# Optimization experiments

Hardware: AMD Instinct MI355X
Metric: run time of the kernel (lower is better)

## Reference

```python
"""Hybrid decoder layer with parallel head groups (Hymba-style), adaLN-conditioned.

Inputs:  x (BATCH, SEQ, D_MODEL) residual stream, c (BATCH, D_MODEL) per-sequence conditioning,
         plus per-layer parameters stacked on a leading DEPTH axis.
Output:  (BATCH, SEQ, D_MODEL).

Per layer:
  mixer sub-layer : adaLN(RMSNorm(x)) -> one combined input projection whose columns are split into
                    [MoBA q | k | v | RG-LRU x-branch | RG-LRU gate-branch];
                    head group A: width-4 causal depthwise conv -> RG-LRU (associative scan) * gelu(gate)
                    head group B: QK-normed NoPE block-sparse attention with learned top-3 block choice
                    each group RMS-normalised, concatenated, one output projection, adaLN gate, residual.
  channel sub-layer: adaLN(RMSNorm(x)) -> up-projection -> width-3 causal depthwise conv -> SiLU-gated
                    product -> down-projection, adaLN gate, residual.
"""
import jax, jax.numpy as jnp
from jax import lax

D_MODEL = 1024
BATCH = 4
SEQ = 8192
DEPTH = 1

ATTN_HEADS = 8
HEAD_DIM = 64
ATTN_WIDTH = ATTN_HEADS * HEAD_DIM
MOBA_BLOCK = 256
MOBA_TOPK = 3
Q_CHUNK = 32
LRU_WIDTH = D_MODEL - ATTN_WIDTH
LRU_HEADS = 8
LRU_HEAD_DIM = LRU_WIDTH // LRU_HEADS
LRU_CONV = 4
LRU_C = 8.0
N_IN = 3 * ATTN_WIDTH + 2 * LRU_WIDTH
D_FF = 2816
FFN_CONV = 3
N_MOD = 6
EPS = 1e-6


def rmsnorm(x, g):
    xf = x.astype(jnp.float32)
    y = xf * lax.rsqrt(jnp.mean(xf * xf, axis=-1, keepdims=True) + EPS)
    return (y * g.astype(jnp.float32)).astype(x.dtype)


def causal_dwconv(x, w, b):
    K = w.shape[0]
    S = x.shape[1]
    xp = jnp.pad(x, ((0, 0), (K - 1, 0), (0, 0)))
    y = xp[:, 0:S] * w[0]
    for j in range(1, K):
        y = y + xp[:, j:j + S] * w[j]
    return y + b


def rg_lru(xb, w_a, b_a, w_x, b_x, lam):
    B, S, _ = xb.shape
    xh = xb.reshape(B, S, LRU_HEADS, LRU_HEAD_DIM)
    r = jax.nn.sigmoid(jnp.einsum('bshi,hij->bshj', xh, w_a).reshape(B, S, LRU_WIDTH) + b_a)
    i = jax.nn.sigmoid(jnp.einsum('bshi,hij->bshj', xh, w_x).reshape(B, S, LRU_WIDTH) + b_x)
    log_a = -LRU_C * r.astype(jnp.float32) * jax.nn.softplus(-lam.astype(jnp.float32))
    a = jnp.exp(log_a)
    u = jnp.sqrt(-jnp.expm1(2.0 * log_a)) * (i * xb).astype(jnp.float32)

    def combine(left, right):
        a1, b1 = left
        a2, b2 = right
        return a1 * a2, a2 * b1 + b2

    _, h = lax.associative_scan(combine, (a, u), axis=1)
    return h.astype(xb.dtype)


def moba_attention(q, k, v):
    B, S, H, Dh = q.shape
    nb = -(-S // MOBA_BLOCK)
    s_pad = nb * MOBA_BLOCK
    pad = ((0, 0), (0, s_pad - S), (0, 0), (0, 0))
    q, k, v = [jnp.pad(t, pad).transpose(0, 2, 1, 3) for t in (q, k, v)]
    k_blk = k.reshape(B, H, nb, MOBA_BLOCK, Dh)
    v_blk = v.reshape(B, H, nb, MOBA_BLOCK, Dh)
    k_mean = jnp.mean(k_blk.astype(jnp.float32), axis=3)
    gate = jnp.einsum('bhsd,bhnd->bhsn', q.astype(jnp.float32), k_mean)
    q_blk_id = jnp.arange(s_pad) // MOBA_BLOCK
    past = jnp.arange(nb)[None, :] < q_blk_id[:, None]
    gate = jnp.where(past, gate, -jnp.inf)
    n_sel = min(MOBA_TOPK, nb)
    top_v, top_i = lax.top_k(gate, n_sel)
    sel_valid = jnp.isfinite(top_v)
    own = jnp.broadcast_to(q_blk_id[None, None, :, None], (B, H, s_pad, 1)).astype(top_i.dtype)
    blk_idx = jnp.concatenate([top_i, own], axis=-1)
    blk_valid = jnp.concatenate([sel_valid, jnp.ones(own.shape, dtype=bool)], axis=-1)

    nc = s_pad // Q_CHUNK

    def to_chunks(t):
        return jnp.moveaxis(t.reshape(B, H, nc, Q_CHUNK, *t.shape[3:]), 2, 0)

    bi = jnp.arange(B)[:, None, None, None]
    hi = jnp.arange(H)[None, :, None, None]
    offs = jnp.arange(MOBA_BLOCK)
    scale = Dh ** -0.5

    def chunk_attn(args):
        c_idx, qc, idx, valid = args
        kg = k_blk[bi, hi, idx]
        vg = v_blk[bi, hi, idx]
        s = jnp.einsum('bhqd,bhqnkd->bhqnk', qc, kg).astype(jnp.float32) * scale
        q_pos = c_idx * Q_CHUNK + jnp.arange(Q_CHUNK)
        k_pos = idx[..., None] * MOBA_BLOCK + offs
        mask = valid[..., None] & (k_pos <= q_pos[:, None, None])
        s = jnp.where(mask, s, -jnp.inf)
        p = jax.nn.softmax(s.reshape(B, H, Q_CHUNK, -1), axis=-1).reshape(s.shape)
        return jnp.einsum('bhqnk,bhqnkd->bhqd', p.astype(vg.dtype), vg)

    out = lax.map(chunk_attn, (jnp.arange(nc), to_chunks(q), to_chunks(blk_idx), to_chunks(blk_valid)))
    out = jnp.moveaxis(out, 0, 2).reshape(B, H, s_pad, Dh)[:, :, :S]
    return out.transpose(0, 2, 1, 3).reshape(B, S, H * Dh)


def setup_inputs(seed: int = 0) -> dict:
    key = jax.random.key(seed)
    ks = jax.random.split(key, 24)
    f32 = jnp.float32
    nrm = lambda k, shape, s: jax.random.normal(k, shape, f32) * s
    gain = lambda k, shape: 1.0 + 0.02 * jax.random.normal(k, shape, f32)
    u = jax.random.uniform(ks[14], (DEPTH, LRU_WIDTH), f32, 0.9, 0.999)
    a_base = u ** (1.0 / LRU_C)
    lru_lambda = jnp.log(a_base) - jnp.log1p(-a_base)
    return {
        "x": jax.random.normal(ks[0], (BATCH, SEQ, D_MODEL), f32),
        "c": jax.random.normal(ks[1], (BATCH, D_MODEL), f32),
        "w_ada": nrm(ks[2], (DEPTH, D_MODEL, N_MOD * D_MODEL), 0.5 * D_MODEL ** -0.5),
        "b_ada": nrm(ks[3], (DEPTH, N_MOD * D_MODEL), 0.02),
        "norm1_g": gain(ks[4], (DEPTH, D_MODEL)),
        "w_in": nrm(ks[5], (DEPTH, D_MODEL, N_IN), D_MODEL ** -0.5),
        "q_norm_g": gain(ks[6], (DEPTH, HEAD_DIM)),
        "k_norm_g": gain(ks[7], (DEPTH, HEAD_DIM)),
        "lru_conv_w": nrm(ks[8], (DEPTH, LRU_CONV, LRU_WIDTH), LRU_CONV ** -0.5),
        "lru_conv_b": nrm(ks[9], (DEPTH, LRU_WIDTH), 0.02),
        "lru_wa": nrm(ks[10], (DEPTH, LRU_HEADS, LRU_HEAD_DIM, LRU_HEAD_DIM), LRU_HEAD_DIM ** -0.5),
        "lru_ba": nrm(ks[11], (DEPTH, LRU_WIDTH), 0.02),
        "lru_wx": nrm(ks[12], (DEPTH, LRU_HEADS, LRU_HEAD_DIM, LRU_HEAD_DIM), LRU_HEAD_DIM ** -0.5),
        "lru_bx": nrm(ks[13], (DEPTH, LRU_WIDTH), 0.02),
        "lru_lambda": lru_lambda,
        "lru_out_g": gain(ks[15], (DEPTH, LRU_WIDTH)),
        "attn_out_g": gain(ks[16], (DEPTH, ATTN_WIDTH)),
        "w_out": nrm(ks[17], (DEPTH, D_MODEL, D_MODEL), D_MODEL ** -0.5),
        "norm2_g": gain(ks[18], (DEPTH, D_MODEL)),
        "w_up": nrm(ks[19], (DEPTH, D_MODEL, 2 * D_FF), D_MODEL ** -0.5),
        "ffn_conv_w": nrm(ks[20], (DEPTH, FFN_CONV, 2 * D_FF), FFN_CONV ** -0.5),
        "ffn_conv_b": nrm(ks[21], (DEPTH, 2 * D_FF), 0.02),
        "w_down": nrm(ks[22], (DEPTH, D_FF, D_MODEL), D_FF ** -0.5),
    }


def reference(x, c, w_ada, b_ada, norm1_g, w_in, q_norm_g, k_norm_g, lru_conv_w, lru_conv_b,
              lru_wa, lru_ba, lru_wx, lru_bx, lru_lambda, lru_out_g, attn_out_g, w_out,
              norm2_g, w_up, ffn_conv_w, ffn_conv_b, w_down):
    B, S, D = x.shape
    for l in range(DEPTH):
        mod = (c @ w_ada[l] + b_ada[l])[:, None, :]
        sh1, sc1, g1, sh2, sc2, g2 = jnp.split(mod, N_MOD, axis=-1)

        h = rmsnorm(x, norm1_g[l]) * (1.0 + sc1) + sh1
        z = h @ w_in[l]
        q, k, v, xr, gr = jnp.split(
            z, [ATTN_WIDTH, 2 * ATTN_WIDTH, 3 * ATTN_WIDTH, 3 * ATTN_WIDTH + LRU_WIDTH], axis=-1)
        q = rmsnorm(q.reshape(B, S, ATTN_HEADS, HEAD_DIM), q_norm_g[l])
        k = rmsnorm(k.reshape(B, S, ATTN_HEADS, HEAD_DIM), k_norm_g[l])
        v = v.reshape(B, S, ATTN_HEADS, HEAD_DIM)
        attn = moba_attention(q, k, v)
        xr = causal_dwconv(xr, lru_conv_w[l], lru_conv_b[l])
        lru = rg_lru(xr, lru_wa[l], lru_ba[l], lru_wx[l], lru_bx[l], lru_lambda[l]) * jax.nn.gelu(gr)
        mix = jnp.concatenate([rmsnorm(lru, lru_out_g[l]), rmsnorm(attn, attn_out_g[l])], axis=-1)
        x = x + g1 * (mix @ w_out[l])

        h2 = rmsnorm(x, norm2_g[l]) * (1.0 + sc2) + sh2
        up = causal_dwconv(h2 @ w_up[l], ffn_conv_w[l], ffn_conv_b[l])
        gate, val = jnp.split(up, 2, axis=-1)
        x = x + g2 * ((jax.nn.silu(gate) * val) @ w_down[l])
    return x
```

## Files before the change

### kernel.hip

```cpp
#include <hip/hip_runtime.h>
#include <cstdio>
#include <cstdint>

#define GAS __attribute__((address_space(1)))
#define LAS __attribute__((address_space(3)))
typedef unsigned short u16;
typedef short s16x8 __attribute__((ext_vector_type(8)));
typedef _Float16 f16x8 __attribute__((ext_vector_type(8)));
typedef __bf16 bf16x8_t __attribute__((ext_vector_type(8)));
typedef float f32x2 __attribute__((ext_vector_type(2)));
typedef float f32x4 __attribute__((ext_vector_type(4)));
typedef float f32x16 __attribute__((ext_vector_type(16)));
typedef unsigned u32x4 __attribute__((ext_vector_type(4)));
typedef unsigned u32x2 __attribute__((ext_vector_type(2)));
typedef GAS unsigned gu32;
#define RLX_AGENT __ATOMIC_RELAXED, __HIP_MEMORY_SCOPE_AGENT

constexpr int D_MODEL = 1024, BATCH = 4, SEQ = 8192, M_TOK = BATCH * SEQ;
constexpr int N_IN = 2560, D_FF = 2816, N_UP = 2 * D_FF, N_MOD = 6 * D_MODEL;
constexpr int NHEAD = 8, HD = 64, AW = 512, NBLK = 32, BLK = 256;
constexpr float EPS = 1e-6f;
constexpr float LOG2E = 1.4426950408889634f;

__device__ __forceinline__ unsigned cvt_pk_bf16(float lo, float hi) { unsigned r; asm volatile("v_cvt_pk_bf16_f32 %0, %1, %2" : "=v"(r) : "v"(lo), "v"(hi)); return r; }
__device__ __forceinline__ unsigned cvt_pk_f16(float lo, float hi) {
    const _Float16 a = (_Float16)lo, b = (_Float16)hi;
    return (unsigned)__builtin_bit_cast(unsigned short, a) | ((unsigned)__builtin_bit_cast(unsigned short, b) << 16);
}
__device__ __forceinline__ float bf_lo(unsigned w) { return __builtin_bit_cast(float, w << 16); }
__device__ __forceinline__ float bf_hi(unsigned w) { return __builtin_bit_cast(float, w & 0xffff0000u); }
__device__ __forceinline__ float sigmoidf_(float v) { return __builtin_amdgcn_rcpf(1.0f + __builtin_amdgcn_exp2f(-v * LOG2E)); }
__device__ __forceinline__ float gelu_tanh(float v) { const float y = 0.7978845608028654f * (v + 0.044715f * v * v * v); return v * sigmoidf_(2.0f * y); }
__device__ __forceinline__ float wave_sum(float v) {
#pragma unroll
    for (int o = 1; o < 64; o <<= 1) v += __shfl_xor(v, o);
    return v;
}

namespace pg8 {
constexpr int BM = 256, BK = 64, HALF = 128, HTB = HALF * BK * 2, STAGE_BYTES = 8 * HTB, NXCD = 8, WGM = 8;
__host__ __device__ __forceinline__ int lds_byte(int r, int c) { const int st = (r >> 4) * 2 + (c >> 5), rr = r & 15, cc = c & 31, ob = rr * 64 + cc * 2; return st * 1024 + (ob ^ (((ob >> 9) & 1) << 5)); }
__host__ __device__ __forceinline__ void stage_rc(int b, int& R, int& C) { const int st = b / 1024, sb = b % 1024, swz = sb ^ (((sb >> 9) & 1) << 5); R = (st >> 1) * 16 + swz / 64; C = (st & 1) * 32 + (swz % 64) / 2; }
__host__ __device__ __forceinline__ int perm32(int rho) { const int n = rho >> 4, i = rho & 15; return 8 * (i >> 2) + 4 * n + (i & 3); }

struct Unit { int pm, pn; };
struct Gemm { const u16* A; const u16* Bt; int M, N, K; };

struct StaticOrder {
    int nM, nN, nwg, G, c;
    __host__ __device__ __forceinline__ void init(int M, int N, int G_, int c_) { nM = M / BM; nN = N / BM; nwg = nM * nN; G = G_; c = c_; }
    __host__ __device__ __forceinline__ bool next(int i, Unit& u) const {
        const long L = (long)i * G + c; if (L >= nwg) return false;
        int wgid = (int)L; { const int q = nwg / NXCD, r = nwg % NXCD, xcd = wgid % NXCD, off = wgid / NXCD; wgid = (xcd < r ? xcd * (q + 1) : r * (q + 1) + (xcd - r) * q) + off; }
        const int nig = WGM * nN, gid = wgid / nig, fm = gid * WGM, gsz = (nM - fm) < WGM ? (nM - fm) : WGM;
        u.pm = fm + ((wgid % nig) % gsz); u.pn = (wgid % nig) / gsz; return true;
    }
    __device__ __forceinline__ void a_ready(const Unit&) const {}
    __device__ __forceinline__ void done(const Unit&) const {}
};

template <bool F16> __device__ __forceinline__ f32x4 mfma16(s16x8 a, s16x8 b, f32x4 c) {
    if constexpr (F16) return __builtin_amdgcn_mfma_f32_16x16x32_f16(__builtin_bit_cast(f16x8, a), __builtin_bit_cast(f16x8, b), c, 0, 0, 0);
    else return __builtin_amdgcn_mfma_f32_16x16x32_bf16(__builtin_bit_cast(bf16x8_t, a), __builtin_bit_cast(bf16x8_t, b), c, 0, 0, 0);
}

template <class Epi, class Sched, bool ALIGN_EPI, bool SP2, bool F16>
__device__ __forceinline__ void gemm_phase(LAS unsigned char* lds, const Gemm g, const Sched& S, const Epi& E) {
    int tid_ = threadIdx.x; asm volatile("" : "+v"(tid_));
    const int tid = tid_, wid = __builtin_amdgcn_readfirstlane(tid >> 6), lane = tid & 63, wr = wid >> 2, wc = wid & 3, fr = lane & 15, fq = lane >> 4;
    const int K = g.K, nt = K / BK;
    unsigned voffA, voffB;
    { int R, C; stage_rc(tid * 16, R, C); const int Rb = Epi::PERM ? ((R & ~31) + perm32(R & 31)) : R;
        voffA = (unsigned)(R * K + C) * 2u; voffB = (unsigned)(Rb * K + C) * 2u; }
    const unsigned rstep64 = (unsigned)(64 * K * 2);
    const size_t kstep = (size_t)(BK * 2);
    const size_t hstep = (size_t)HALF * K * 2;
    const size_t tstep = 2 * hstep;
    const unsigned ldsw = (unsigned)wid * 1024u;
    const int aoff = lds_byte(wr * 64 + fr, fq * 8), boff = lds_byte(wc * 32 + fr, fq * 8);
#define PG8_SA(b, h) (((b) * 2 + (h)) * HTB)
#define PG8_SB(b, h) ((4 + (b) * 2 + (h)) * HTB)
#define PG8_STAGE(bufoff, gbase, voff) do { _Pragma("unroll") for (int _i = 0; _i < 2; ++_i) \
        __builtin_amdgcn_global_load_lds((const unsigned*)((const char*)(gbase) + _i * rstep64 + (voff)), (LAS unsigned*)(lds + (bufoff) + ldsw + _i * 8192), 16, 0, 0); } while (0)
#define PG8_LDA(dst, b, h) do { _Pragma("unroll") for (int m = 0; m < 4; ++m) _Pragma("unroll") for (int k = 0; k < 2; ++k) dst[m][k] = *(const LAS s16x8*)(lds + PG8_SA(b, h) + aoff + m * 2048 + k * 1024); } while (0)
#define PG8_LDB(dst, b, h) do { _Pragma("unroll") for (int n = 0; n < 2; ++n) _Pragma("unroll") for (int k = 0; k < 2; ++k) dst[n][k] = *(const LAS s16x8*)(lds + PG8_SB(b, h) + boff + n * 2048 + k * 1024); } while (0)
#define PG8_MMA(ai, bj, At, Bt) do { __builtin_amdgcn_s_setprio(1); _Pragma("unroll") for (int m = 0; m < 4; ++m) _Pragma("unroll") for (int n = 0; n < 2; ++n) _Pragma("unroll") for (int k = 0; k < 2; ++k) \
        acc[ai][bj][m][n] = mfma16<F16>(Bt[n][k], At[m][k], acc[ai][bj][m][n]); __builtin_amdgcn_s_setprio(0); } while (0)
#define PG8_WAIT_V(n) asm volatile("s_waitcnt vmcnt(" #n ")" ::: "memory")
#define PG8_WAIT_L(n) asm volatile("s_waitcnt lgkmcnt(" #n ")" ::: "memory")
#define PG8_BAR __builtin_amdgcn_s_barrier()
#define PG8_SCHED __builtin_amdgcn_sched_barrier(0)
    Unit cur, nxt; int ui = 0;
    if (!S.next(0, cur)) return;
    f32x4 acc[2][2][4][2];
#pragma unroll
    for (int a = 0; a < 2; ++a)
#pragma unroll
        for (int b = 0; b < 2; ++b)
#pragma unroll
            for (int m = 0; m < 4; ++m)
#pragma unroll
                for (int n = 0; n < 2; ++n) acc[a][b][m][n] = (f32x4){0.f, 0.f, 0.f, 0.f};
    s16x8 At[4][2], B0[2][2], B1[2][2];
    const char* cA = (const char*)g.A + (size_t)cur.pm * tstep; const char* cB = (const char*)g.Bt + (size_t)cur.pn * tstep;
    S.a_ready(cur);
    if constexpr (SP2) {
        PG8_STAGE(PG8_SB(0, 0), cB, voffB); PG8_STAGE(PG8_SB(0, 1), cB + hstep, voffB); PG8_STAGE(PG8_SA(0, 0), cA, voffA); PG8_STAGE(PG8_SA(0, 1), cA + hstep, voffA);
        if (wr == 1) PG8_BAR;
        PG8_WAIT_V(2); PG8_BAR;
        PG8_STAGE(PG8_SB(1, 0), cB + kstep, voffB); PG8_STAGE(PG8_SA(1, 0), cA + kstep, voffA); PG8_STAGE(PG8_SB(1, 1), cB + hstep + kstep, voffB);
        PG8_WAIT_V(6); PG8_BAR;
    } else {
        PG8_STAGE(PG8_SB(0, 0), cB, voffB); PG8_STAGE(PG8_SA(0, 0), cA, voffA); PG8_STAGE(PG8_SB(0, 1), cB + hstep, voffB); PG8_STAGE(PG8_SA(0, 1), cA + hstep, voffA);
        if (wr == 1) PG8_BAR;
        PG8_WAIT_V(4); PG8_BAR;
        PG8_STAGE(PG8_SB(1, 0), cB + kstep, voffB); PG8_STAGE(PG8_SA(1, 0), cA + kstep, voffA); PG8_STAGE(PG8_SB(1, 1), cB + hstep + kstep, voffB);
        PG8_WAIT_V(6); PG8_BAR;
    }
    for (;;) {
        const bool has_next = S.next(ui + 1, nxt);
        const char* nA = has_next ? (const char*)g.A + (size_t)nxt.pm * tstep : cA; const char* nB = has_next ? (const char*)g.Bt + (size_t)nxt.pn * tstep : cB;
        for (int t = 0; t < nt; t += 2) {
            const bool last = (t == nt - 2);
            const char* a1 = cA + (size_t)(t + 1) * kstep;
            const char* a2 = last ? nA : cA + (size_t)(t + 2) * kstep; const char* b2 = last ? nB : cB + (size_t)(t + 2) * kstep;
            const char* a3 = a2 + kstep; const char* b3 = b2 + kstep;
            if (last && has_next) S.a_ready(nxt);
            if constexpr (SP2) {
            PG8_LDB(B0, 0, 0); PG8_LDB(B1, 0, 1); PG8_SCHED; PG8_LDA(At, 0, 0); PG8_STAGE(PG8_SA(1, 1), a1 + hstep, voffA);
            PG8_WAIT_V(8); PG8_WAIT_L(0); PG8_BAR; PG8_MMA(0, 0, At, B0); PG8_MMA(0, 1, At, B1); PG8_BAR; PG8_SCHED;
            PG8_LDA(At, 0, 1); PG8_STAGE(PG8_SB(0, 0), b2, voffB); PG8_STAGE(PG8_SB(0, 1), b2 + hstep, voffB); PG8_STAGE(PG8_SA(0, 0), a2, voffA);
            PG8_WAIT_V(8); PG8_WAIT_L(0); PG8_BAR; PG8_MMA(1, 0, At, B0); PG8_MMA(1, 1, At, B1); PG8_BAR; PG8_SCHED;
            PG8_LDB(B0, 1, 0); PG8_LDB(B1, 1, 1); PG8_SCHED; PG8_LDA(At, 1, 0); PG8_STAGE(PG8_SA(0, 1), a2 + hstep, voffA);
            PG8_WAIT_V(8); PG8_WAIT_L(0); PG8_BAR; PG8_MMA(0, 0, At, B0); PG8_MMA(0, 1, At, B1); PG8_BAR; PG8_SCHED;
            PG8_LDA(At, 1, 1); PG8_STAGE(PG8_SB(1, 0), b3, voffB); PG8_STAGE(PG8_SB(1, 1), b3 + hstep, voffB); PG8_STAGE(PG8_SA(1, 0), a3, voffA);
            PG8_WAIT_V(8); PG8_WAIT_L(0); PG8_BAR; PG8_MMA(1, 0, At, B0); PG8_MMA(1, 1, At, B1); PG8_BAR; PG8_SCHED;
            } else {
            PG8_LDB(B0, 0, 0); PG8_SCHED; PG8_LDA(At, 0, 0); PG8_STAGE(PG8_SA(1, 1), a1 + hstep, voffA);
            PG8_WAIT_L(8); PG8_BAR; PG8_WAIT_L(0); PG8_MMA(0, 0, At, B0); PG8_BAR; PG8_SCHED;
            PG8_LDB(B1, 0, 1); PG8_STAGE(PG8_SB(0, 0), b2, voffB);
            PG8_BAR; PG8_WAIT_L(0); PG8_MMA(0, 1, At, B1); PG8_BAR;
            PG8_LDA(At, 0, 1); PG8_STAGE(PG8_SA(0, 0), a2, voffA);
            PG8_BAR; PG8_WAIT_L(0); PG8_MMA(1, 0, At, B0); PG8_BAR; PG8_SCHED;
            PG8_STAGE(PG8_SB(0, 1), b2 + hstep, voffB);
            PG8_WAIT_V(6); PG8_BAR; PG8_MMA(1, 1, At, B1); PG8_BAR;
            PG8_LDB(B0, 1, 0); PG8_SCHED; PG8_LDA(At, 1, 0); PG8_STAGE(PG8_SA(0, 1), a2 + hstep, voffA);
            PG8_WAIT_L(8); PG8_BAR; PG8_WAIT_L(0); PG8_MMA(0, 0, At, B0); PG8_BAR; PG8_SCHED;
            PG8_LDB(B1, 1, 1); PG8_STAGE(PG8_SB(1, 0), b3, voffB);
            PG8_BAR; PG8_WAIT_L(0); PG8_MMA(0, 1, At, B1); PG8_BAR;
            PG8_LDA(At, 1, 1); PG8_STAGE(PG8_SA(1, 0), a3, voffA);
            PG8_BAR; PG8_WAIT_L(0); PG8_MMA(1, 0, At, B0); PG8_BAR; PG8_SCHED;
            PG8_STAGE(PG8_SB(1, 1), b3 + hstep, voffB);
            PG8_WAIT_V(6); PG8_BAR; PG8_MMA(1, 1, At, B1); PG8_BAR;
            }
        }
        if constexpr (ALIGN_EPI) { if (wr == 0) PG8_BAR; }
        E(acc, cur, wr, wc, fr, fq); S.done(cur);
        if (!has_next) break;
#pragma unroll
        for (int a = 0; a < 2; ++a)
#pragma unroll
            for (int b = 0; b < 2; ++b)
#pragma unroll
                for (int m = 0; m < 4; ++m)
#pragma unroll
                    for (int n = 0; n < 2; ++n) acc[a][b][m][n] = (f32x4){0.f, 0.f, 0.f, 0.f};
        cur = nxt; cA = nA; cB = nB; ++ui;
        if constexpr (ALIGN_EPI) { if (wr == 1) PG8_BAR; }
    }
    PG8_WAIT_V(0);
    if constexpr (!ALIGN_EPI) { if (wr == 0) PG8_BAR; }
    PG8_BAR;
#undef PG8_SA
#undef PG8_SB
#undef PG8_STAGE
#undef PG8_LDA
#undef PG8_LDB
#undef PG8_MMA
#undef PG8_WAIT_V
#undef PG8_WAIT_L
#undef PG8_BAR
#undef PG8_SCHED
}

struct EpiBf16 {
    static constexpr bool PERM = true;
    u16* O; int ldc;
    __device__ __forceinline__ void operator()(const f32x4 (&acc)[2][2][4][2], const Unit& u, int wr, int wc, int fr, int fq) const {
        const int row0 = u.pm * BM + wr * 64 + fr; const int col0 = u.pn * BM + wc * 32 + 8 * fq;
#pragma unroll
        for (int ai = 0; ai < 2; ++ai)
#pragma unroll
            for (int m = 0; m < 4; ++m) { u16* rowp = O + (size_t)(row0 + ai * HALF + m * 16) * ldc + col0;
#pragma unroll
                for (int bj = 0; bj < 2; ++bj) { const f32x4 v0 = acc[ai][bj][m][0], v1 = acc[ai][bj][m][1];
                    u32x4 w; w.x = cvt_pk_bf16(v0[0], v0[1]); w.y = cvt_pk_bf16(v0[2], v0[3]); w.z = cvt_pk_bf16(v1[0], v1[1]); w.w = cvt_pk_bf16(v1[2], v1[3]);
                    *(u32x4*)(rowp + bj * HALF) = w; } }
    }
};
struct EpiResid {
    static constexpr bool PERM = false;
    const float* base; float* out; const float* gate;
    __device__ __forceinline__ void operator()(const f32x4 (&acc)[2][2][4][2], const Unit& u, int wr, int wc, int fr, int fq) const {
        const int row0 = u.pm * BM + wr * 64 + fr, col0 = u.pn * BM + wc * 32 + 4 * fq;
        const int b = (u.pm * BM) / SEQ;
        f32x4 gv[2][2];
#pragma unroll
        for (int bj = 0; bj < 2; ++bj)
#pragma unroll
            for (int n = 0; n < 2; ++n) gv[bj][n] = *(const f32x4*)(gate + (size_t)b * N_MOD + col0 + bj * HALF + n * 16);
#pragma unroll
        for (int ai = 0; ai < 2; ++ai)
#pragma unroll
            for (int m = 0; m < 4; ++m) { const size_t off = (size_t)(row0 + ai * HALF + m * 16) * D_MODEL + col0;
#pragma unroll
                for (int bj = 0; bj < 2; ++bj)
#pragma unroll
                    for (int n = 0; n < 2; ++n) { const f32x4 bs = *(const f32x4*)(base + off + bj * HALF + n * 16);
                        *(f32x4*)(out + off + bj * HALF + n * 16) = bs + gv[bj][n] * acc[ai][bj][m][n]; } }
    }
};
struct EpiInProj {
    static constexpr bool PERM = true;
    float* QF; u16* KB; u16* VT; u16* XR; u16* GG; float* KM; const float* gq; const float* gk;
    __device__ __forceinline__ void operator()(const f32x4 (&acc)[2][2][4][2], const Unit& u, int wr, int wc, int fr, int fq) const {
        const int type = u.pn >> 1, head = (u.pn & 1) * 4 + wc;
        const int b = (u.pm * BM) / SEQ, blk = u.pm % NBLK;
        const int tok0 = u.pm * BM + wr * 64 + fr;
        const int bh = b * NHEAD + head;
        if (type <= 1) {
            const float* gp = type == 0 ? gq : gk;
            f32x4 gv[2][2];
#pragma unroll
            for (int bj = 0; bj < 2; ++bj)
#pragma unroll
                for (int n = 0; n < 2; ++n) gv[bj][n] = *(const f32x4*)(gp + 32 * bj + 8 * fq + 4 * n);
            f32x4 cs[2][2];
#pragma unroll
            for (int bj = 0; bj < 2; ++bj)
#pragma unroll
                for (int n = 0; n < 2; ++n) cs[bj][n] = (f32x4){0.f, 0.f, 0.f, 0.f};
#pragma unroll
            for (int ai = 0; ai < 2; ++ai)
#pragma unroll
                for (int m = 0; m < 4; ++m) {
                    float ss = 0.f;
#pragma unroll
                    for (int bj = 0; bj < 2; ++bj)
#pragma unroll
                        for (int n = 0; n < 2; ++n) { const f32x4 x = acc[ai][bj][m][n]; ss += (x[0] * x[0] + x[1] * x[1]) + (x[2] * x[2] + x[3] * x[3]); }
                    ss += __shfl_xor(ss, 16); ss += __shfl_xor(ss, 32);
                    const float rstd = 1.0f / sqrtf(ss * (1.0f / 64.0f) + EPS);
                    const int tok = tok0 + ai * HALF + m * 16, s = tok % SEQ;
                    const size_t rowoff = ((size_t)bh * SEQ + s) * HD + 8 * fq;
#pragma unroll
                    for (int bj = 0; bj < 2; ++bj) {
                        const f32x4 v0 = acc[ai][bj][m][0] * rstd * gv[bj][0], v1 = acc[ai][bj][m][1] * rstd * gv[bj][1];
                        if (type == 0) { *(f32x4*)(QF + rowoff + 32 * bj) = v0; *(f32x4*)(QF + rowoff + 32 * bj + 4) = v1; }
                        else { u32x4 w; w.x = cvt_pk_bf16(v0[0], v0[1]); w.y = cvt_pk_bf16(v0[2], v0[3]); w.z = cvt_pk_bf16(v1[0], v1[1]); w.w = cvt_pk_bf16(v1[2], v1[3]);
                            const int kw = s & 255, c8 = 4 * bj + fq;
                            *(u32x4*)(KB + ((size_t)bh * NBLK + blk) * (BLK * HD) + ((((kw >> 5) * 4 + (c8 >> 1)) * 2 + (c8 & 1)) * 32 + (kw & 31)) * 8) = w; cs[bj][0] += v0; cs[bj][1] += v1; }
                    }
                }
            if (type == 1) {
#pragma unroll
                for (int bj = 0; bj < 2; ++bj)
#pragma unroll
                    for (int n = 0; n < 2; ++n)
#pragma unroll
                        for (int i = 0; i < 4; ++i) { float v = cs[bj][n][i]; v += __shfl_xor(v, 1); v += __shfl_xor(v, 2); v += __shfl_xor(v, 4); v += __shfl_xor(v, 8);
                            if (fr == 0) atomicAdd(KM + (((size_t)(b * NBLK + blk) * NHEAD + head) * HD + 32 * bj + 8 * fq + 4 * n + i), v); }
            }
        } else if (type == 2) {
            const int hip = (fr >> 2) & 1, ep = 4 * (fr >> 3) + (fr & 3);
#pragma unroll
            for (int ai = 0; ai < 2; ++ai)
#pragma unroll
                for (int m = 0; m < 4; ++m) { const int kw = ai * HALF + wr * 64 + m * 16 + fr;
#pragma unroll
                    for (int bj = 0; bj < 2; ++bj)
#pragma unroll
                        for (int n = 0; n < 2; ++n) { const f32x4 x = acc[ai][bj][m][n]; const unsigned w0 = cvt_pk_bf16(x[0], x[1]), w1 = cvt_pk_bf16(x[2], x[3]);
                            u16* dst = VT + ((size_t)bh * NBLK + blk) * (BLK * HD) + (((((kw >> 5) * 2 + ((kw >> 4) & 1)) * 2 + bj) * 2 + hip) * 32 + 8 * fq + 4 * n) * 8 + ep;
                            dst[0] = (u16)(w0 & 0xffffu); dst[8] = (u16)(w0 >> 16); dst[16] = (u16)(w1 & 0xffffu); dst[24] = (u16)(w1 >> 16); } }
        } else {
            u16* O = type == 3 ? XR : GG;
#pragma unroll
            for (int ai = 0; ai < 2; ++ai)
#pragma unroll
                for (int m = 0; m < 4; ++m) { const int tok = tok0 + ai * HALF + m * 16; u16* rowp = O + (size_t)tok * AW + head * HD + 8 * fq;
#pragma unroll
                    for (int bj = 0; bj < 2; ++bj) { f32x4 v0 = acc[ai][bj][m][0], v1 = acc[ai][bj][m][1];
                        if (type == 4) {
#pragma unroll
                            for (int i = 0; i < 4; ++i) { v0[i] = gelu_tanh(v0[i]); v1[i] = gelu_tanh(v1[i]); } }
                        u32x4 w; w.x = cvt_pk_bf16(v0[0], v0[1]); w.y = cvt_pk_bf16(v0[2], v0[3]); w.z = cvt_pk_bf16(v1[0], v1[1]); w.w = cvt_pk_bf16(v1[2], v1[3]);
                        *(u32x4*)(rowp + 32 * bj) = w; } }
        }
    }
};

__device__ __forceinline__ float dpp_f(float old, float x, int ctrl) {
    return 0.f; }
#define DPPF(old, x, ctrl) __builtin_bit_cast(float, __builtin_amdgcn_update_dpp(__builtin_bit_cast(int, (float)(old)), __builtin_bit_cast(int, (float)(x)), (ctrl), 0xf, 0xf, false))
struct EpiFFN {
    static constexpr bool PERM = true;
    u16* ACT; float* RAW; const float* cw; const float* cb; LAS float* XB;
    __device__ __forceinline__ void operator()(const f32x4 (&acc)[2][2][4][2], const Unit& u, int wr, int wc, int fr, int fq) const {
        const int f0 = u.pn * 128 + wc * 32 + 8 * fq;
        if (fr >= 14) {
#pragma unroll
            for (int ai = 0; ai < 2; ++ai)
#pragma unroll
                for (int bj = 0; bj < 2; ++bj)
#pragma unroll
                    for (int n = 0; n < 2; ++n) *(LAS f32x4*)(XB + (((((ai * 2 + wr) * 4 + wc) * 2 + (fr - 14)) * 4 + fq) * 16 + (bj * 2 + n) * 4)) = acc[ai][bj][3][n];
        }
        if (wr == 1 && fr >= 14) {
#pragma unroll
            for (int bj = 0; bj < 2; ++bj)
#pragma unroll
                for (int n = 0; n < 2; ++n) *(f32x4*)(RAW + ((size_t)u.pm * 4 + 2 + (fr - 14)) * N_UP + bj * D_FF + f0 + 4 * n) = acc[1][bj][3][n];
        }
        if (wr == 0 && fr < 2) {
#pragma unroll
            for (int bj = 0; bj < 2; ++bj)
#pragma unroll
                for (int n = 0; n < 2; ++n) *(f32x4*)(RAW + ((size_t)u.pm * 4 + fr) * N_UP + bj * D_FF + f0 + 4 * n) = acc[0][bj][0][n];
        }
        asm volatile("s_waitcnt lgkmcnt(0)" ::: "memory"); __builtin_amdgcn_s_barrier(); asm volatile("" ::: "memory");
        unsigned pk[2][4][2][2];
#pragma unroll
        for (int n = 0; n < 2; ++n) {
            const f32x4 wg0 = *(const f32x4*)(cw + f0 + 4 * n), wg1 = *(const f32x4*)(cw + N_UP + f0 + 4 * n), wg2 = *(const f32x4*)(cw + 2 * N_UP + f0 + 4 * n), bg = *(const f32x4*)(cb + f0 + 4 * n);
            const f32x4 wv0 = *(const f32x4*)(cw + D_FF + f0 + 4 * n), wv1 = *(const f32x4*)(cw + N_UP + D_FF + f0 + 4 * n), wv2 = *(const f32x4*)(cw + 2 * N_UP + D_FF + f0 + 4 * n), bv = *(const f32x4*)(cb + D_FF + f0 + 4 * n);
#pragma unroll
            for (int ai = 0; ai < 2; ++ai) {
                const bool hasprev = (wr == 1) || (ai == 1);
                const int src = (wr == 1) ? (ai * 2 + 0) : ((ai - 1) * 2 + 1);
                f32x4 t1g = (f32x4){0.f, 0.f, 0.f, 0.f}, t2g = t1g, t1v = t1g, t2v = t1g;
                if (hasprev) {
                    const LAS float* xb1 = XB + ((((src * 4 + wc) * 2 + 1) * 4 + fq) * 16);
                    const LAS float* xb2 = XB + ((((src * 4 + wc) * 2 + (fr == 0 ? 0 : 1)) * 4 + fq) * 16);
                    t1g = *(const LAS f32x4*)(xb1 + (0 * 2 + n) * 4); t1v = *(const LAS f32x4*)(xb1 + (1 * 2 + n) * 4);
                    t2g = *(const LAS f32x4*)(xb2 + (0 * 2 + n) * 4); t2v = *(const LAS f32x4*)(xb2 + (1 * 2 + n) * 4);
                }
#pragma unroll
                for (int m = 0; m < 4; ++m) {
                    const f32x4 xg = acc[ai][0][m][n], xv = acc[ai][1][m][n];
                    if (m > 0) {
                        const f32x4 pg = acc[ai][0][m - 1][n], pv = acc[ai][1][m - 1][n];
#pragma unroll
                        for (int i = 0; i < 4; ++i) { t1g[i] = DPPF(0.f, pg[i], 0x121); t2g[i] = DPPF(0.f, pg[i], 0x122); t1v[i] = DPPF(0.f, pv[i], 0x121); t2v[i] = DPPF(0.f, pv[i], 0x122); }
                    }
                    float o[4];
#pragma unroll
                    for (int i = 0; i < 4; ++i) {
                        const float g1 = DPPF(t1g[i], xg[i], 0x111), g2 = DPPF(t2g[i], xg[i], 0x112);
                        const float v1 = DPPF(t1v[i], xv[i], 0x111), v2 = DPPF(t2v[i], xv[i], 0x112);
                        const float cg = ((wg0[i] * g2 + wg1[i] * g1) + wg2[i] * xg[i]) + bg[i];
                        const float cv = ((wv0[i] * v2 + wv1[i] * v1) + wv2[i] * xv[i]) + bv[i];
                        o[i] = cg * sigmoidf_(cg) * cv;
                    }
                    pk[ai][m][n][0] = cvt_pk_bf16(o[0], o[1]); pk[ai][m][n][1] = cvt_pk_bf16(o[2], o[3]);
                }
            }
        }
#pragma unroll
        for (int ai = 0; ai < 2; ++ai)
#pragma unroll
            for (int m = 0; m < 4; ++m) {
                const int row = u.pm * BM + ai * HALF + wr * 64 + m * 16 + fr;
                if (!(ai == 0 && m == 0 && wr == 0 && fr < 2)) {
                    u32x4 w; w.x = pk[ai][m][0][0]; w.y = pk[ai][m][0][1]; w.z = pk[ai][m][1][0]; w.w = pk[ai][m][1][1];
                    *(u32x4*)(ACT + (size_t)row * D_FF + f0) = w; }
            }
    }
};
}
#ifndef ATT_DUP
#define ATT_DUP 0
#endif

constexpr size_t MiB = 1u << 20;
constexpr size_t WS_CTL = 0;
constexpr size_t WS_KM = 1 * MiB;
constexpr size_t CTL_ZERO_BYTES = 2 * MiB;
constexpr size_t WS_MOD = 2 * MiB;
constexpr size_t WS_WIN = 3 * MiB;
constexpr size_t WS_WO = 8 * MiB;
constexpr size_t WS_WUP = 10 * MiB;
constexpr size_t WS_WDN = 21 * MiB;
constexpr size_t WS_WA = 27 * MiB;
constexpr size_t WS_WX = 27 * MiB + 65536;
constexpr size_t WS_AGG = 28 * MiB;
constexpr size_t WS_SSQL = 29 * MiB;
constexpr size_t WS_SSQA = 30 * MiB;
constexpr size_t WS_H = 32 * MiB;
constexpr size_t WS_QF = 96 * MiB;
constexpr size_t WS_KB = 160 * MiB;
constexpr size_t WS_VT = 192 * MiB;
constexpr size_t WS_XR = 224 * MiB;
constexpr size_t WS_GG = 256 * MiB;
constexpr size_t WS_ATT = 288 * MiB;
constexpr size_t WS_LRU = 320 * MiB;
constexpr size_t WS_MIX = 352 * MiB;
constexpr size_t WS_RAW = 96 * MiB;
constexpr size_t WS_ACT = 272 * MiB;
constexpr size_t WS_END = 448 * MiB;
constexpr int CW_BAR = 4096;

constexpr int RING_BYTES = 131072;
constexpr int MISC_OFF = 160 * 1024 - 256;
constexpr int XB_OFF = RING_BYTES;
constexpr int CLDS_OFF = RING_BYTES + 4096;
constexpr int LDS_BYTES = 160 * 1024;
constexpr int NT = 512, NWAVES = 8;

#define XB_TMO      128
#define XB_XCNT(j)  (256  + 64 * (j))
#define XB_XSUB(j)  (1280 + 64 * (j))
#define XB_XGEN(j)  (2304 + 64 * (j))
#define XB_TOP      3328
#define XB_TOPGEN   3392
#define XCD_BAR_WORDS 3456
#define XB_SPIN_CAP (1u << 18)
__device__ __forceinline__ unsigned xb_ld(unsigned* p)              { return __hip_atomic_load(p, __ATOMIC_RELAXED, __HIP_MEMORY_SCOPE_AGENT); }
__device__ __forceinline__ unsigned xb_add(unsigned* p, unsigned v) { return __hip_atomic_fetch_add(p, v, __ATOMIC_RELAXED, __HIP_MEMORY_SCOPE_AGENT); }
__device__ __forceinline__ unsigned xb_xcc_id() { return (unsigned)__builtin_amdgcn_s_getreg((3 << 11) | 20) & 0xFu; }
#define XB_SPIN(cond, bar) do { unsigned _sp = 0; while (cond) { __builtin_amdgcn_s_sleep(1); \
    if ((++_sp & 255u) == 0u) { if (xb_ld(&(bar)[XB_TMO])) break; if (_sp > XB_SPIN_CAP) { atomicAdd(&(bar)[XB_TMO], 1u); break; } } } } while (0)
struct XcdBarrier { unsigned* bar; unsigned x; volatile LAS unsigned* st; };
__device__ __forceinline__ XcdBarrier xcd_barrier_post(unsigned* bar, volatile LAS unsigned* st) {
    XcdBarrier b; b.bar = bar; b.x = xb_xcc_id(); b.st = st;
    if (threadIdx.x == 0) (void)xb_add(&bar[XB_XCNT(b.x)], 1u);
    return b;
}
__device__ __forceinline__ void xcd_barrier_complete(unsigned* bar, unsigned x, unsigned& nloc, unsigned& nx) {
    const unsigned G = gridDim.x * gridDim.y * gridDim.z;
    unsigned sum, cnt, mine, sp = 0u;
    for (;;) {
        sum = 0u; cnt = 0u; mine = 0u;
#pragma unroll
        for (unsigned j = 0; j < 16; ++j) { const unsigned c = xb_ld(&bar[XB_XCNT(j)]); sum += c; cnt += (c > 0u) ? 1u : 0u; mine = (j == x) ? c : mine; }
        if (sum == G) break;
        __builtin_amdgcn_s_sleep(1);
        if ((++sp & 255u) == 0u) { if (xb_ld(&bar[XB_TMO])) break; if (sp > XB_SPIN_CAP) { atomicAdd(&bar[XB_TMO], 1u); break; } }
    }
    nloc = mine > 0u ? mine : 1u; nx = cnt > 0u ? cnt : 1u;
}
__device__ __forceinline__ void xcd_barrier(const XcdBarrier& b) {
    asm volatile("s_waitcnt vmcnt(0)" ::: "memory");
    __syncthreads();
    if (threadIdx.x == 0) {
        unsigned* bar = b.bar;
        __builtin_amdgcn_s_waitcnt(0);
        unsigned nloc = b.st[0], nx = b.st[1];
        if (nloc == 0u) { xcd_barrier_complete(bar, b.x, nloc, nx); b.st[0] = nloc; b.st[1] = nx; }
        const unsigned old = xb_add(&bar[XB_XSUB(b.x)], 1u);
        const unsigned gen = old / nloc;
        if (old + 1u == (gen + 1u) * nloc) {
            __builtin_amdgcn_fence(__ATOMIC_RELEASE, "agent");
            asm volatile("s_waitcnt vmcnt(0)" ::: "memory");
            const unsigned og = xb_add(&bar[XB_TOP], 1u);
            const unsigned tg = og / nx;
            if (og + 1u == (tg + 1u) * nx) xb_add(&bar[XB_TOPGEN], 1u);
            else XB_SPIN(xb_ld(&bar[XB_TOPGEN]) == tg, bar);
            __builtin_amdgcn_fence(__ATOMIC_ACQUIRE, "agent");
            xb_add(&bar[XB_XGEN(b.x)], 1u);
            asm volatile("s_waitcnt vmcnt(0)" ::: "memory");
        } else {
            XB_SPIN(xb_ld(&bar[XB_XGEN(b.x)]) == gen, bar);
            __builtin_amdgcn_fence(__ATOMIC_ACQUIRE, "agent");
            asm volatile("s_waitcnt vmcnt(0)" ::: "memory");
        }
    }
    __syncthreads();
}

struct Args { const float* in[23]; float* out; unsigned char* ws; int ph_lo, ph_hi; };
struct Frame {
    LAS unsigned char* lds;
    int tid, lane, wave, vcu, G;
    const Args* pa;
    __device__ __forceinline__ const float* x() const { return pa->in[0]; }
    __device__ __forceinline__ const float* c() const { return pa->in[1]; }
    __device__ __forceinline__ const float* w_ada() const { return pa->in[2]; }
    __device__ __forceinline__ const float* b_ada() const { return pa->in[3]; }
    __device__ __forceinline__ const float* norm1_g() const { return pa->in[4]; }
    __device__ __forceinline__ const float* w_in() const { return pa->in[5]; }
    __device__ __forceinline__ const float* q_norm_g() const { return pa->in[6]; }
    __device__ __forceinline__ const float* k_norm_g() const { return pa->in[7]; }
    __device__ __forceinline__ const float* lru_conv_w() const { return pa->in[8]; }
    __device__ __forceinline__ const float* lru_conv_b() const { return pa->in[9]; }
    __device__ __forceinline__ const float* lru_wa() const { return pa->in[10]; }
    __device__ __forceinline__ const float* lru_ba() const { return pa->in[11]; }
    __device__ __forceinline__ const float* lru_wx() const { return pa->in[12]; }
    __device__ __forceinline__ const float* lru_bx() const { return pa->in[13]; }
    __device__ __forceinline__ const float* lru_lambda() const { return pa->in[14]; }
    __device__ __forceinline__ const float* lru_out_g() const { return pa->in[15]; }
    __device__ __forceinline__ const float* attn_out_g() const { return pa->in[16]; }
    __device__ __forceinline__ const float* w_out() const { return pa->in[17]; }
    __device__ __forceinline__ const float* norm2_g() const { return pa->in[18]; }
    __device__ __forceinline__ const float* w_up() const { return pa->in[19]; }
    __device__ __forceinline__ const float* ffn_conv_w() const { return pa->in[20]; }
    __device__ __forceinline__ const float* ffn_conv_b() const { return pa->in[21]; }
    __device__ __forceinline__ const float* w_down() const { return pa->in[22]; }
    float* out; unsigned char* ws;
};
#define LDS_WAIT() asm volatile("s_waitcnt lgkmcnt(0)" ::: "memory")

template <int MODE>
__device__ __forceinline__ void p0_transpose_item(const float* W, int K, int N, u16* WT, LAS float* scr, int item, int lane) {
    const int nblk = N / 32, kb = item / nblk, nb = item % nblk, k0 = 64 * kb, n0 = 32 * nb;
#pragma unroll 8
    for (int i = 0; i < 32; ++i) { const int kk = 2 * i + (lane >> 5); scr[kk * 33 + (lane & 31)] = W[(size_t)(k0 + kk) * N + n0 + (lane & 31)]; }
    LDS_WAIT(); asm volatile("" ::: "memory");
    const int c = lane & 7;
#pragma unroll
    for (int j = 0; j < 4; ++j) { const int n = (lane >> 3) + 8 * j; const LAS float* s = scr + (8 * c) * 33 + n;
        u32x4 o;
        if (MODE == 1) { o.x = cvt_pk_f16(s[0 * 33], s[1 * 33]); o.y = cvt_pk_f16(s[2 * 33], s[3 * 33]); o.z = cvt_pk_f16(s[4 * 33], s[5 * 33]); o.w = cvt_pk_f16(s[6 * 33], s[7 * 33]); }
        else { o.x = cvt_pk_bf16(s[0 * 33], s[1 * 33]); o.y = cvt_pk_bf16(s[2 * 33], s[3 * 33]); o.z = cvt_pk_bf16(s[4 * 33], s[5 * 33]); o.w = cvt_pk_bf16(s[6 * 33], s[7 * 33]); }
        int nn = n0 + n;
        if (MODE == 1) nn = (nn & ~255) + 128 * ((nn >> 5) & 1) + 32 * ((nn >> 6) & 3) + (nn & 31);
        if (MODE == 2) { const int bj = nn >= D_FF ? 1 : 0, f = nn - bj * D_FF; nn = 256 * (f >> 7) + 128 * bj + (f & 127); }
        *(GAS u32x4*)(WT + (size_t)nn * K + k0 + 8 * c) = o; }
    LDS_WAIT(); asm volatile("" ::: "memory");
}
__device__ __forceinline__ void p0_prologue(Frame& F) {
    unsigned char* wsp = F.ws; asm volatile("" : "+s"(wsp));
    LAS float* cl = (LAS float*)(F.lds + CLDS_OFF);
    for (int i = F.tid; i < BATCH * D_MODEL; i += NT) cl[i] = F.c()[i];
    __syncthreads();
    LAS float* scr = (LAS float*)(F.lds + F.wave * 16384);
    const int gw = F.vcu * NWAVES + F.wave, NGW = F.G * NWAVES;
    constexpr int I_MOD = N_MOD / 64;
    constexpr int I_IN = (D_MODEL / 64) * (N_IN / 32), I_O = (D_MODEL / 64) * (D_MODEL / 32), I_UP = (D_MODEL / 64) * (N_UP / 32), I_DN = (D_FF / 64) * (D_MODEL / 32), I_L = 8 * 2;
    constexpr int NITEMS = I_MOD + I_IN + I_O + I_UP + I_DN + 2 * I_L;
    u16* WinT = (u16*)(wsp + WS_WIN); u16* WoT = (u16*)(wsp + WS_WO); u16* WupT = (u16*)(wsp + WS_WUP); u16* WdT = (u16*)(wsp + WS_WDN);
    u16* WaT = (u16*)(wsp + WS_WA); u16* WxT = (u16*)(wsp + WS_WX);
    float* MOD = (float*)(wsp + WS_MOD);
    for (int it = gw; it < NITEMS; it += NGW) {
        int r = it;
        if (r < I_MOD) {
            const int col = r * 64 + F.lane; float a0 = 0.f, a1 = 0.f, a2 = 0.f, a3 = 0.f;
            const float* wp = F.w_ada() + col;
#pragma unroll 8
            for (int k = 0; k < D_MODEL; ++k) { const float w = wp[(size_t)k * N_MOD];
                a0 += cl[k] * w; a1 += cl[D_MODEL + k] * w; a2 += cl[2 * D_MODEL + k] * w; a3 += cl[3 * D_MODEL + k] * w; }
            const float bb = F.b_ada()[col];
            MOD[col] = a0 + bb; MOD[N_MOD + col] = a1 + bb; MOD[2 * N_MOD + col] = a2 + bb; MOD[3 * N_MOD + col] = a3 + bb;
            continue; }
        r -= I_MOD;
        if (r < I_IN) { p0_transpose_item<1>(F.w_in(), D_MODEL, N_IN, WinT, scr, r, F.lane); continue; } r -= I_IN;
        if (r < I_O) { p0_transpose_item<0>(F.w_out(), D_MODEL, D_MODEL, WoT, scr, r, F.lane); continue; } r -= I_O;
        if (r < I_UP) { p0_transpose_item<2>(F.w_up(), D_MODEL, N_UP, WupT, scr, r, F.lane); continue; } r -= I_UP;
        if (r < I_DN) { p0_transpose_item<0>(F.w_down(), D_FF, D_MODEL, WdT, scr, r, F.lane); continue; } r -= I_DN;
        if (r < I_L) { const int h = r >> 1; p0_transpose_item<0>(F.lru_wa() + h * 4096, 64, 64, WaT + h * 4096, scr, r & 1, F.lane); continue; } r -= I_L;
        { const int h = r >> 1; p0_transpose_item<0>(F.lru_wx() + h * 4096, 64, 64, WxT + h * 4096, scr, r & 1, F.lane); }
    }
}

template <bool F16>
__device__ __forceinline__ void rownorm_phase(Frame& F, const float* X, const float* g, const float* sh, const float* sc, u16* O) {
    const int gw = F.vcu * NWAVES + F.wave, NGW = F.G * NWAVES;
    for (int m = gw; m < M_TOK; m += NGW) {
        const int b = m / SEQ;
        const GAS f32x4* xr = (const GAS f32x4*)(X + (size_t)m * D_MODEL) + F.lane;
        f32x4 v[4]; float s = 0.f;
#pragma unroll
        for (int j = 0; j < 4; ++j) { v[j] = xr[64 * j]; s += (v[j].x * v[j].x + v[j].y * v[j].y) + (v[j].z * v[j].z + v[j].w * v[j].w); }
        const float rstd = 1.0f / sqrtf(wave_sum(s) * (1.0f / D_MODEL) + EPS);
        GAS u32x2* o8 = (GAS u32x2*)(O + (size_t)m * D_MODEL) + F.lane;
#pragma unroll
        for (int j = 0; j < 4; ++j) {
            const int col = 4 * F.lane + 256 * j;
            const f32x4 gv = *(const f32x4*)(g + col), shv = *(const f32x4*)(sh + (size_t)b * N_MOD + col), scv = *(const f32x4*)(sc + (size_t)b * N_MOD + col);
            const f32x4 y = (v[j] * rstd) * gv * (scv + 1.0f) + shv;
            u32x2 w;
            if (F16) { w.x = cvt_pk_f16(y.x, y.y); w.y = cvt_pk_f16(y.z, y.w); } else { w.x = cvt_pk_bf16(y.x, y.y); w.y = cvt_pk_bf16(y.z, y.w); }
            o8[64 * j] = w; }
    }
}

__device__ __forceinline__ int crow(int r, int hi) { return (r & 3) + 8 * (r >> 2) + 4 * hi; }
constexpr int AL_QS = 0, AL_SLOT = 32768, AL_LSL = 131072, AL_LIST = 134144, AL_CNT = 150528, AL_MISC = 150656, AL_KMS = 150912;
__device__ __forceinline__ void attn_tile(const u16* Kp, const u16* Vp, const s16x8 (&qf)[4], int nkt, bool own, int tt, int qidx, int hi, float c1, float c2, f32x16& o0, f32x16& o1, float& lsum) {
#pragma unroll
    for (int r = 0; r < 16; ++r) { o0[r] = 0.f; o1[r] = 0.f; }
    lsum = 0.f;
    s16x8 kc[4], kn[4], vc[4];
#pragma unroll
    for (int s = 0; s < 4; ++s) { kc[s] = *(const GAS s16x8*)(Kp + s * 512); kn[s] = kc[s]; }
#pragma unroll 1
    for (int kt = 0; kt < nkt; ++kt) {
#pragma unroll
        for (int s = 0; s < 4; ++s) vc[s] = *(const GAS s16x8*)(Vp + (kt * 4 + s) * 512);
        if (kt + 1 < nkt) {
#pragma unroll
            for (int s = 0; s < 4; ++s) kn[s] = *(const GAS s16x8*)(Kp + ((kt + 1) * 4 + s) * 512);
        }
        f32x16 p;
#pragma unroll
        for (int r = 0; r < 16; ++r) p[r] = 0.f;
#pragma unroll
        for (int s = 0; s < 4; ++s) p = __builtin_amdgcn_mfma_f32_32x32x16_bf16(__builtin_bit_cast(bf16x8_t, kc[s]), __builtin_bit_cast(bf16x8_t, qf[s]), p, 0, 0, 0);
        const bool diag = own && (kt == tt);
#pragma unroll
        for (int r = 0; r < 16; ++r) { float e = __builtin_amdgcn_exp2f(p[r] * c1 - c2);
            if (diag && (32 * kt + crow(r, hi) > qidx)) e = 0.f;
            p[r] = e; lsum += e; }
#pragma unroll
        for (int s2 = 0; s2 < 2; ++s2) {
            u32x4 pw; pw.x = cvt_pk_bf16(p[8 * s2 + 0], p[8 * s2 + 1]); pw.y = cvt_pk_bf16(p[8 * s2 + 2], p[8 * s2 + 3]); pw.z = cvt_pk_bf16(p[8 * s2 + 4], p[8 * s2 + 5]); pw.w = cvt_pk_bf16(p[8 * s2 + 6], p[8 * s2 + 7]);
            const bf16x8_t pa = __builtin_bit_cast(bf16x8_t, pw);
            o0 = __builtin_amdgcn_mfma_f32_32x32x16_bf16(pa, __builtin_bit_cast(bf16x8_t, vc[2 * s2]), o0, 0, 0, 0);
            o1 = __builtin_amdgcn_mfma_f32_32x32x16_bf16(pa, __builtin_bit_cast(bf16x8_t, vc[2 * s2 + 1]), o1, 0, 0, 0);
        }
#pragma unroll
        for (int s = 0; s < 4; ++s) kc[s] = kn[s];
    }
}
__device__ __forceinline__ void attn_item(Frame& F, int bh, int i, float c1, float c2) {
    unsigned char* wsp = F.ws; asm volatile("" : "+s"(wsp));
    const float* QF = (const float*)(wsp + WS_QF); const u16* KB = (const u16*)(wsp + WS_KB); const u16* VT = (const u16*)(wsp + WS_VT);
    const float* KM = (const float*)(wsp + WS_KM); u16* ATT = (u16*)(wsp + WS_ATT); float* SSQA = (float*)(wsp + WS_SSQA);
    LAS u16* QS = (LAS u16*)(F.lds + AL_QS); LAS u16* SLOT = (LAS u16*)(F.lds + AL_SLOT); LAS float* LSL = (LAS float*)(F.lds + AL_LSL);
    LAS float* KMS = (LAS float*)(F.lds + AL_KMS); LAS u16* LIST = (LAS u16*)(F.lds + AL_LIST); LAS int* CNT = (LAS int*)(F.lds + AL_CNT);
    const int tid = F.tid, lane = F.lane, wave = F.wave, hi = lane >> 5, l31 = lane & 31;
    const int b = bh / NHEAD, h = bh % NHEAD;
    for (int u = tid; u < (3 * 32768 + 3072) / 16; u += NT) *(LAS u32x4*)(F.lds + AL_SLOT + u * 16) = (u32x4){0u, 0u, 0u, 0u};
    if (tid < 32) CNT[tid] = 0;
    for (int u = tid; u < NBLK * HD; u += NT) { const int n = u >> 6, d = u & 63; KMS[u] = KM[(((size_t)(b * NBLK + n)) * NHEAD + h) * HD + d] * (1.0f / 256.0f); }
    __syncthreads();
    {
        const int q = tid >> 1, half = tid & 1;
        const GAS f32x4* qrow = (const GAS f32x4*)(QF + ((size_t)bh * SEQ + (size_t)i * BLK + q) * HD);
        f32x4 qv[16];
#pragma unroll
        for (int d = 0; d < 16; ++d) qv[d] = qrow[d];
#pragma unroll
        for (int d = 0; d < 4; ++d) { const f32x4 a = qv[2 * d], c = qv[2 * d + 1], a2 = qv[8 + 2 * d], c2 = qv[8 + 2 * d + 1];
            u32x4 w, w2; w.x = cvt_pk_bf16(a.x, a.y); w.y = cvt_pk_bf16(a.z, a.w); w.z = cvt_pk_bf16(c.x, c.y); w.w = cvt_pk_bf16(c.z, c.w);
            w2.x = cvt_pk_bf16(a2.x, a2.y); w2.y = cvt_pk_bf16(a2.z, a2.w); w2.z = cvt_pk_bf16(c2.x, c2.y); w2.w = cvt_pk_bf16(c2.z, c2.w);
            if (half) w = w2;
            *(LAS u32x4*)(QS + q * 64 + 32 * half + 8 * d) = w; }
        float v0 = -INFINITY, v1 = -INFINITY, v2 = -INFINITY; int i0 = -1, i1 = -1, i2 = -1;
        for (int nn = 0; nn < 16; ++nn) {
            const int n = 16 * half + nn;
            const LAS f32x4* kr = (const LAS f32x4*)(KMS + n * 64);
            float g = 0.f;
#pragma unroll
            for (int d = 0; d < 16; ++d) { const f32x4 kv = kr[d]; g = fmaf(qv[d].x, kv.x, g); g = fmaf(qv[d].y, kv.y, g); g = fmaf(qv[d].z, kv.z, g); g = fmaf(qv[d].w, kv.w, g); }
            if (n >= i) g = -INFINITY;
            if (g > v0) { v2 = v1; i2 = i1; v1 = v0; i1 = i0; v0 = g; i0 = n; }
            else if (g > v1) { v2 = v1; i2 = i1; v1 = g; i1 = n; }
            else if (g > v2) { v2 = g; i2 = n; }
        }
        const float pv0 = __shfl_xor(v0, 1), pv1 = __shfl_xor(v1, 1), pv2 = __shfl_xor(v2, 1);
        const int pi0 = __shfl_xor(i0, 1), pi1 = __shfl_xor(i1, 1), pi2 = __shfl_xor(i2, 1);
        if (half == 0) {
            float av[3] = {v0, v1, v2}, bv[3] = {pv0, pv1, pv2}; int ai[3] = {i0, i1, i2}, bi[3] = {pi0, pi1, pi2};
            int sel[3]; int pa = 0, pb = 0;
#pragma unroll
            for (int k = 0; k < 3; ++k) {
                const float ca = pa == 0 ? av[0] : (pa == 1 ? av[1] : av[2]); const int cai = pa == 0 ? ai[0] : (pa == 1 ? ai[1] : ai[2]);
                const float cb = pb == 0 ? bv[0] : (pb == 1 ? bv[1] : bv[2]); const int cbi = pb == 0 ? bi[0] : (pb == 1 ? bi[1] : bi[2]);
                if (ca >= cb) { sel[k] = cai; ++pa; } else { sel[k] = cbi; ++pb; }
            }
#pragma unroll
            for (int k = 0; k < 3; ++k) if (sel[k] >= 0) { const int pos = __hip_atomic_fetch_add(&CNT[sel[k]], 1, __ATOMIC_RELAXED, __HIP_MEMORY_SCOPE_WORKGROUP); LIST[sel[k] * 256 + pos] = (u16)(q | (k << 8)); }
        }
    }
    __syncthreads();
    {
        int base = 0;
        for (int j = 0; j < i; ++j) {
            const int cntj = __builtin_amdgcn_readfirstlane(CNT[j]);
            const int ntj = (cntj + 31) >> 5;
            for (int t = base + ((wave - base) & 7); t < base + ntj; t += 8) {
                const int tt = t - base;
                const int ridx = 32 * tt + l31; const bool valid = ridx < cntj;
                const int ent = valid ? (int)LIST[j * 256 + ridx] : 0;
                const int qidx = ent & 255;
                s16x8 qf[4];
#pragma unroll
                for (int s = 0; s < 4; ++s) qf[s] = *(const LAS s16x8*)(QS + qidx * 64 + 16 * s + 8 * hi);
                const size_t boff = ((size_t)bh * NBLK + j) * (BLK * HD) + lane * 8;
                f32x16 o0, o1; float lsum;
                attn_tile(KB + boff, VT + boff, qf, 8, false, 0, qidx, hi, c1, c2, o0, o1, lsum);
                const int srow = valid ? ((ent >> 8) * 256 + qidx) : -1;
                lsum += __shfl_xor(lsum, 32);
                if (valid && hi == 0) LSL[srow] = lsum;
#pragma unroll
                for (int r = 0; r < 16; ++r) { const int sr = __shfl(srow, crow(r, hi));
                    if (sr >= 0) { const unsigned w = cvt_pk_bf16(o0[r], o1[r]); SLOT[sr * 64 + l31] = (u16)(w & 0xffffu); SLOT[sr * 64 + 32 + l31] = (u16)(w >> 16); }
                    if ((r & 3) == 3) asm volatile("" ::: "memory"); }
            }
            base += ntj;
        }
    }
    f32x16 oo0, oo1; float lown;
    {
        s16x8 qf[4];
#pragma unroll
        for (int s = 0; s < 4; ++s) qf[s] = *(const LAS s16x8*)(QS + (32 * wave + l31) * 64 + 16 * s + 8 * hi);
        const size_t boff = ((size_t)bh * NBLK + i) * (BLK * HD) + lane * 8;
        attn_tile(KB + boff, VT + boff, qf, wave + 1, true, wave, 32 * wave + l31, hi, c1, c2, oo0, oo1, lown);
    }
    __syncthreads();
    {
        const int q = 32 * wave + l31;
        float lt = lown + __shfl_xor(lown, 32);
        lt += LSL[q] + LSL[256 + q] + LSL[512 + q];
        const float inv = 1.0f / lt;
#pragma unroll
        for (int r = 0; r < 16; ++r) { const int rl = crow(r, hi), qq = 32 * wave + rl; const float iv = __shfl(inv, rl);
            float a = oo0[r], c = oo1[r];
#pragma unroll
            for (int k = 0; k < 3; ++k) { a += __builtin_bit_cast(float, (unsigned)SLOT[(k * 256 + qq) * 64 + l31] << 16); c += __builtin_bit_cast(float, (unsigned)SLOT[(k * 256 + qq) * 64 + 32 + l31] << 16); }
            const unsigned w = cvt_pk_bf16(a * iv, c * iv);
            QS[qq * 64 + l31] = (u16)(w & 0xffffu); QS[qq * 64 + 32 + l31] = (u16)(w >> 16);
            if ((r & 3) == 3) asm volatile("" ::: "memory"); }
        LDS_WAIT(); asm volatile("" ::: "memory");
#pragma unroll
        for (int it = 0; it < 4; ++it) { const int c = lane + 64 * it, row = c >> 3, ch = c & 7;
            const u32x4 w = *(const LAS u32x4*)(QS + (32 * wave + row) * 64 + 8 * ch);
            const size_t tok = (size_t)b * SEQ + (size_t)i * BLK + 32 * wave + row;
            *(GAS u32x4*)(ATT + tok * AW + h * HD + 8 * ch) = w;
            float ss = bf_lo(w.x) * bf_lo(w.x) + bf_hi(w.x) * bf_hi(w.x) + bf_lo(w.y) * bf_lo(w.y) + bf_hi(w.y) * bf_hi(w.y) + bf_lo(w.z) * bf_lo(w.z) + bf_hi(w.z) * bf_hi(w.z) + bf_lo(w.w) * bf_lo(w.w) + bf_hi(w.w) * bf_hi(w.w);
            ss += __shfl_xor(ss, 1); ss += __shfl_xor(ss, 2); ss += __shfl_xor(ss, 4);
            if (ch == 0) SSQA[tok * NHEAD + h] = ss; }
    }
    __syncthreads();
}
__device__ __forceinline__ void attn_phase(Frame& F) {
    LAS float* mm = (LAS float*)(F.lds + AL_MISC);
    if (F.tid < 64) { float a = fabsf(F.q_norm_g()[F.tid]), c = fabsf(F.k_norm_g()[F.tid]);
#pragma unroll
        for (int o = 1; o < 64; o <<= 1) { a = fmaxf(a, __shfl_xor(a, o)); c = fmaxf(c, __shfl_xor(c, o)); }
        if (F.tid == 0) { mm[0] = a; mm[1] = c; } }
    __syncthreads();
    const float C = 8.0f * mm[0] * mm[1];
    const float c1 = 0.125f * LOG2E, c2 = C * LOG2E;
    __syncthreads();
    if (F.G == 256) {
        const int xcd = F.vcu >> 5, k = F.vcu & 31;
#pragma unroll 1
        for (int r = 0; r < 4; ++r) attn_item(F, xcd * 4 + r, (r & 1) ? 31 - k : k, c1, c2);
    } else {
        for (int it = F.vcu; it < BATCH * NHEAD * NBLK; it += F.G) attn_item(F, it >> 5, it & 31, c1, c2);
    }
}

constexpr int LL_CW = 0;
template <bool FINAL>
__device__ __forceinline__ void lru_item(Frame& F, int b, int chunk) {
    unsigned char* wsp = F.ws; asm volatile("" : "+s"(wsp));
    const u16* XR = (const u16*)(wsp + WS_XR); const u16* GG = (const u16*)(wsp + WS_GG);
    const u16* WaT = (const u16*)(wsp + WS_WA); const u16* WxT = (const u16*)(wsp + WS_WX);
    float* AGG = (float*)(wsp + WS_AGG); u16* LRU = (u16*)(wsp + WS_LRU); float* SSQL = (float*)(wsp + WS_SSQL);
    const int lane = F.lane, hd = F.wave, hi = lane >> 5, j = lane & 31;
    LAS float* CW = (LAS float*)(F.lds + LL_CW + hd * 1280);
    for (int u = lane; u < 320; u += 64) CW[u] = (u < 256) ? F.lru_conv_w()[(u >> 6) * AW + hd * HD + (u & 63)] : F.lru_conv_b()[hd * HD + (u - 256)];
    LDS_WAIT(); asm volatile("" ::: "memory");
    float ba[2], bx[2], sp8[2], carry[2], arun[2];
#pragma unroll
    for (int ct = 0; ct < 2; ++ct) { const int c = hd * HD + 32 * ct + j; ba[ct] = F.lru_ba()[c]; bx[ct] = F.lru_bx()[c];
        sp8[ct] = 8.0f * log1pf(expf(-F.lru_lambda()[c])); carry[ct] = 0.f; arun[ct] = 1.f;
        if (FINAL) { float hcar = 0.f; for (int cc = 0; cc < chunk; ++cc) { const f32x2 ah = *(const f32x2*)(AGG + (((size_t)(b * 64 + cc)) * AW + c) * 2); hcar = ah.x * hcar + ah.y; } carry[ct] = hcar; } }
    for (int tile = 0; tile < 4; ++tile) {
        const int t0 = chunk * 128 + tile * 32;
        const int pos = t0 + j;
        s16x8 af[4], gf[4];
#pragma unroll
        for (int s = 0; s < 4; ++s) {
            const int ch0 = 16 * s + 8 * hi;
            float xc[8];
            { const LAS f32x4* bp = (const LAS f32x4*)(CW + 256 + ch0); const f32x4 b0 = bp[0], b1 = bp[1];
              xc[0] = b0.x; xc[1] = b0.y; xc[2] = b0.z; xc[3] = b0.w; xc[4] = b1.x; xc[5] = b1.y; xc[6] = b1.z; xc[7] = b1.w; }
            float accv[8];
#pragma unroll
            for (int e = 0; e < 8; ++e) accv[e] = 0.f;
#pragma unroll
            for (int jj = 0; jj < 4; ++jj) {
                const int p = pos - 3 + jj;
                u32x4 xw = (u32x4){0u, 0u, 0u, 0u};
                if (p >= 0) xw = *(const GAS u32x4*)(XR + ((size_t)b * SEQ + p) * AW + hd * HD + ch0);
                const LAS f32x4* wp = (const LAS f32x4*)(CW + jj * 64 + ch0); const f32x4 w0 = wp[0], w1 = wp[1];
                accv[0] += w0.x * bf_lo(xw.x); accv[1] += w0.y * bf_hi(xw.x); accv[2] += w0.z * bf_lo(xw.y); accv[3] += w0.w * bf_hi(xw.y);
                accv[4] += w1.x * bf_lo(xw.z); accv[5] += w1.y * bf_hi(xw.z); accv[6] += w1.z * bf_lo(xw.w); accv[7] += w1.w * bf_hi(xw.w);
            }
#pragma unroll
            for (int e = 0; e < 8; ++e) xc[e] += accv[e];
            u32x4 aw; aw.x = cvt_pk_bf16(xc[0], xc[1]); aw.y = cvt_pk_bf16(xc[2], xc[3]); aw.z = cvt_pk_bf16(xc[4], xc[5]); aw.w = cvt_pk_bf16(xc[6], xc[7]);
            af[s] = __builtin_bit_cast(s16x8, aw);
            if (FINAL) gf[s] = *(const GAS s16x8*)(GG + ((size_t)b * SEQ + pos) * AW + hd * HD + ch0);
        }
        float ssacc[16];
#pragma unroll
        for (int r = 0; r < 16; ++r) ssacc[r] = 0.f;
#pragma unroll
        for (int ct = 0; ct < 2; ++ct) {
            f32x16 aA, aX, aI, aG;
#pragma unroll
            for (int r = 0; r < 16; ++r) { aA[r] = 0.f; aX[r] = 0.f; aI[r] = 0.f; aG[r] = 0.f; }
#pragma unroll
            for (int s = 0; s < 4; ++s) {
                const size_t woff = ((size_t)hd * 64 + 32 * ct + j) * 64 + 16 * s + 8 * hi;
                const s16x8 wa = *(const GAS s16x8*)(WaT + woff), wx = *(const GAS s16x8*)(WxT + woff);
                s16x8 id;
#pragma unroll
                for (int e = 0; e < 8; ++e) id[e] = (16 * s + 8 * hi + e == 32 * ct + j) ? (short)0x3F80 : (short)0;
                const bf16x8_t a = __builtin_bit_cast(bf16x8_t, af[s]);
                aA = __builtin_amdgcn_mfma_f32_32x32x16_bf16(a, __builtin_bit_cast(bf16x8_t, wa), aA, 0, 0, 0);
                aX = __builtin_amdgcn_mfma_f32_32x32x16_bf16(a, __builtin_bit_cast(bf16x8_t, wx), aX, 0, 0, 0);
                aI = __builtin_amdgcn_mfma_f32_32x32x16_bf16(a, __builtin_bit_cast(bf16x8_t, id), aI, 0, 0, 0);
                if (FINAL) aG = __builtin_amdgcn_mfma_f32_32x32x16_bf16(__builtin_bit_cast(bf16x8_t, gf[s]), __builtin_bit_cast(bf16x8_t, id), aG, 0, 0, 0);
            }
            float av[16], uv[16];
#pragma unroll
            for (int r = 0; r < 16; ++r) {
                const float rr = sigmoidf_(aA[r] + ba[ct]), ii = sigmoidf_(aX[r] + bx[ct]);
                const float la = -rr * sp8[ct];
                const float a = __builtin_amdgcn_exp2f(la * LOG2E);
                const float x2 = 2.0f * la;
                const float om = (x2 > -0.05f) ? -x2 * (1.0f + x2 * 0.5f * (1.0f + x2 * (1.0f / 3.0f) * (1.0f + x2 * 0.25f))) : 1.0f - a * a;
                av[r] = a; uv[r] = sqrtf(om) * (ii * aI[r]);
            }
            float Ag[4], Ug[4];
#pragma unroll
            for (int g = 0; g < 4; ++g) { float A = av[4 * g], U = uv[4 * g];
#pragma unroll
                for (int e = 1; e < 4; ++e) { A *= av[4 * g + e]; U = av[4 * g + e] * U + uv[4 * g + e]; }
                Ag[g] = A; Ug[g] = U; }
            float h = carry[ct], ap = arun[ct];
            float hin[4];
#pragma unroll
            for (int g = 0; g < 4; ++g) {
                const float pA = __shfl_xor(Ag[g], 32), pU = __shfl_xor(Ug[g], 32);
                const float fA = hi ? pA : Ag[g], fU = hi ? pU : Ug[g], sA = hi ? Ag[g] : pA, sU = hi ? Ug[g] : pU;
                const float h1 = fA * h + fU;
                hin[g] = hi ? h1 : h;
                h = sA * h1 + sU; ap *= fA * sA;
            }
            carry[ct] = h; arun[ct] = ap;
            if (FINAL) {
#pragma unroll
                for (int g = 0; g < 4; ++g) { float hh = hin[g];
#pragma unroll
                    for (int e = 0; e < 4; ++e) { const int r = 4 * g + e; hh = av[r] * hh + uv[r]; const float o = hh * aG[r]; ssacc[r] += o * o;
                        const size_t tok = (size_t)b * SEQ + t0 + crow(r, hi);
                        LRU[tok * AW + hd * HD + 32 * ct + j] = (u16)(cvt_pk_bf16(o, 0.f) & 0xffffu); } }
            }
        }
        if (FINAL) {
#pragma unroll
            for (int r = 0; r < 16; ++r) {
                const size_t tok = (size_t)b * SEQ + t0 + crow(r, hi);
                float ss = ssacc[r];
                ss += __shfl_xor(ss, 1); ss += __shfl_xor(ss, 2); ss += __shfl_xor(ss, 4); ss += __shfl_xor(ss, 8); ss += __shfl_xor(ss, 16);
                if (j == 0) SSQL[tok * NHEAD + hd] = ss;
            }
        }
    }
    if (!FINAL) { if (hi == 0) {
#pragma unroll
        for (int ct = 0; ct < 2; ++ct) { const int c = hd * HD + 32 * ct + j; *(f32x2*)(AGG + (((size_t)(b * 64 + chunk)) * AW + c) * 2) = (f32x2){arun[ct], carry[ct]}; } } }
}
template <bool FINAL>
__device__ __forceinline__ void lru_phase(Frame& F) {
    for (int it = F.vcu; it < BATCH * 64; it += F.G) { lru_item<FINAL>(F, it >> 6, it & 63); }
}

__device__ __forceinline__ void mix_phase(Frame& F) {
    unsigned char* wsp = F.ws; asm volatile("" : "+s"(wsp));
    const u16* LRU = (const u16*)(wsp + WS_LRU); const u16* ATT = (const u16*)(wsp + WS_ATT);
    const float* SSQL = (const float*)(wsp + WS_SSQL); const float* SSQA = (const float*)(wsp + WS_SSQA); u16* MIX = (u16*)(wsp + WS_MIX);
    const int gw = F.vcu * NWAVES + F.wave, NGW = F.G * NWAVES, lane = F.lane;
    const f32x4 gl0 = *(const f32x4*)(F.lru_out_g() + 8 * lane), gl1 = *(const f32x4*)(F.lru_out_g() + 8 * lane + 4);
    const f32x4 ga0 = *(const f32x4*)(F.attn_out_g() + 8 * lane), ga1 = *(const f32x4*)(F.attn_out_g() + 8 * lane + 4);
    for (int m = gw; m < M_TOK; m += NGW) {
        const f32x4 s0 = *(const GAS f32x4*)(SSQL + (size_t)m * 8), s1 = *(const GAS f32x4*)(SSQL + (size_t)m * 8 + 4);
        const f32x4 t0 = *(const GAS f32x4*)(SSQA + (size_t)m * 8), t1 = *(const GAS f32x4*)(SSQA + (size_t)m * 8 + 4);
        const float ssl = ((s0.x + s0.y) + (s0.z + s0.w)) + ((s1.x + s1.y) + (s1.z + s1.w));
        const float ssa = ((t0.x + t0.y) + (t0.z + t0.w)) + ((t1.x + t1.y) + (t1.z + t1.w));
        const float rl = 1.0f / sqrtf(ssl * (1.0f / AW) + EPS), ra = 1.0f / sqrtf(ssa * (1.0f / AW) + EPS);
        const u32x4 lw = *(const GAS u32x4*)(LRU + (size_t)m * AW + 8 * lane), aw = *(const GAS u32x4*)(ATT + (size_t)m * AW + 8 * lane);
        u32x4 o;
        o.x = cvt_pk_bf16(bf_lo(lw.x) * rl * gl0.x, bf_hi(lw.x) * rl * gl0.y); o.y = cvt_pk_bf16(bf_lo(lw.y) * rl * gl0.z, bf_hi(lw.y) * rl * gl0.w);
        o.z = cvt_pk_bf16(bf_lo(lw.z) * rl * gl1.x, bf_hi(lw.z) * rl * gl1.y); o.w = cvt_pk_bf16(bf_lo(lw.w) * rl * gl1.z, bf_hi(lw.w) * rl * gl1.w);
        *(GAS u32x4*)(MIX + (size_t)m * D_MODEL + 8 * lane) = o;
        o.x = cvt_pk_bf16(bf_lo(aw.x) * ra * ga0.x, bf_hi(aw.x) * ra * ga0.y); o.y = cvt_pk_bf16(bf_lo(aw.y) * ra * ga0.z, bf_hi(aw.y) * ra * ga0.w);
        o.z = cvt_pk_bf16(bf_lo(aw.z) * ra * ga1.x, bf_hi(aw.z) * ra * ga1.y); o.w = cvt_pk_bf16(bf_lo(aw.w) * ra * ga1.z, bf_hi(aw.w) * ra * ga1.w);
        *(GAS u32x4*)(MIX + (size_t)m * D_MODEL + AW + 8 * lane) = o;
    }
}

__device__ __forceinline__ void ffn_fixup(Frame& F, unsigned char* wsp, int pm) {
    const float* RAW = (const float*)(wsp + WS_RAW); u16* ACT = (u16*)(wsp + WS_ACT);
    const float* cw = F.ffn_conv_w(); const float* cb = F.ffn_conv_b();
    const bool first = (pm % NBLK) == 0;
    for (int f = F.tid; f < D_FF; f += NT) {
        float xg[4], xv[4];
        xg[0] = first ? 0.f : RAW[((size_t)(pm - 1) * 4 + 2) * N_UP + f]; xg[1] = first ? 0.f : RAW[((size_t)(pm - 1) * 4 + 3) * N_UP + f];
        xv[0] = first ? 0.f : RAW[((size_t)(pm - 1) * 4 + 2) * N_UP + D_FF + f]; xv[1] = first ? 0.f : RAW[((size_t)(pm - 1) * 4 + 3) * N_UP + D_FF + f];
        xg[2] = RAW[((size_t)pm * 4 + 0) * N_UP + f]; xg[3] = RAW[((size_t)pm * 4 + 1) * N_UP + f];
        xv[2] = RAW[((size_t)pm * 4 + 0) * N_UP + D_FF + f]; xv[3] = RAW[((size_t)pm * 4 + 1) * N_UP + D_FF + f];
        const float wg0 = cw[f], wg1 = cw[N_UP + f], wg2 = cw[2 * N_UP + f], bg = cb[f];
        const float wv0 = cw[D_FF + f], wv1 = cw[N_UP + D_FF + f], wv2 = cw[2 * N_UP + D_FF + f], bv = cb[D_FF + f];
#pragma unroll
        for (int r = 0; r < 2; ++r) {
            const float cg = ((wg0 * xg[r] + wg1 * xg[r + 1]) + wg2 * xg[r + 2]) + bg;
            const float cv = ((wv0 * xv[r] + wv1 * xv[r + 1]) + wv2 * xv[r + 2]) + bv;
            ACT[((size_t)pm * 256 + r) * D_FF + f] = (u16)(cvt_pk_bf16(cg * sigmoidf_(cg) * cv, 0.f) & 0xffffu);
        }
    }
}

constexpr int N_PHASES = 10;
__global__ void __launch_bounds__(NT, 2) hymba_fwd(Args args) {
    extern __shared__ __attribute__((aligned(16))) unsigned char lds_raw[];
    Frame F;
    F.lds = (LAS unsigned char*)lds_raw;
    F.tid = threadIdx.x; F.lane = F.tid & 63; F.wave = __builtin_amdgcn_readfirstlane(F.tid >> 6);
    F.G = gridDim.x; { const int bx = blockIdx.x; F.vcu = (F.G % 8 == 0) ? (bx % 8) * (F.G / 8) + bx / 8 : bx; }
    F.pa = &args;
    F.out = args.out; F.ws = args.ws;
    volatile LAS unsigned* MISC = (volatile LAS unsigned*)(F.lds + MISC_OFF);
    if (F.tid < 32) MISC[F.tid] = 0u;
    __syncthreads();
    const int lo = args.ph_lo, hi = args.ph_hi;
    unsigned* ctl = (unsigned*)(F.ws + WS_CTL);
    XcdBarrier bar; bar.bar = ctl + CW_BAR; bar.x = 0; bar.st = nullptr;
    if (hi - lo > 1) bar = xcd_barrier_post(ctl + CW_BAR, MISC + 8);
#ifndef PHASE_MASK
#define PHASE_MASK 0x3FF
#endif
#define IN(k) (((PHASE_MASK >> (k)) & 1) && lo <= (k) && (k) < hi)
#ifndef DUP_MASK
#define DUP_MASK 0
#endif
#define REP(k) _Pragma("unroll 1") for (int rep_ = 0; rep_ < 1 + ((DUP_MASK >> (k)) & 1); ++rep_)
#define SEAM(k) do { if (IN(k) && IN((k) + 1)) xcd_barrier(bar); } while (0)
#define MOD ((float*)(wsp + WS_MOD))
#define H ((u16*)(wsp + WS_H))

    if (IN(0)) { unsigned char* wsp = F.ws; asm volatile("" : "+s"(wsp)); { int t_ = threadIdx.x; asm volatile("" : "+v"(t_)); F.tid = t_; F.lane = t_ & 63; F.wave = __builtin_amdgcn_readfirstlane(t_ >> 6); } REP(0) p0_prologue(F); SEAM(0); }
    if (IN(1)) { unsigned char* wsp = F.ws; asm volatile("" : "+s"(wsp)); { int t_ = threadIdx.x; asm volatile("" : "+v"(t_)); F.tid = t_; F.lane = t_ & 63; F.wave = __builtin_amdgcn_readfirstlane(t_ >> 6); } REP(1) rownorm_phase<true>(F, F.x(), F.norm1_g(), MOD + 0, MOD + 1024, H); SEAM(1); }
    if (IN(2)) { unsigned char* wsp = F.ws; asm volatile("" : "+s"(wsp)); { int t_ = threadIdx.x; asm volatile("" : "+v"(t_)); F.tid = t_; F.lane = t_ & 63; F.wave = __builtin_amdgcn_readfirstlane(t_ >> 6); }
        pg8::Gemm g{H, (const u16*)(wsp + WS_WIN), M_TOK, N_IN, D_MODEL}; pg8::StaticOrder S; S.init(M_TOK, N_IN, F.G, (int)blockIdx.x);
        pg8::EpiInProj E{(float*)(wsp + WS_QF), (u16*)(wsp + WS_KB), (u16*)(wsp + WS_VT), (u16*)(wsp + WS_XR), (u16*)(wsp + WS_GG), (float*)(wsp + WS_KM), F.q_norm_g(), F.k_norm_g()};
        REP(2) pg8::gemm_phase<pg8::EpiInProj, pg8::StaticOrder, true, true, true>(F.lds, g, S, E);
        SEAM(2);
    }
    if (IN(3)) { unsigned char* wsp = F.ws; asm volatile("" : "+s"(wsp)); { int t_ = threadIdx.x; asm volatile("" : "+v"(t_)); F.tid = t_; F.lane = t_ & 63; F.wave = __builtin_amdgcn_readfirstlane(t_ >> 6); } REP(3) attn_phase(F); REP(13) lru_phase<false>(F); SEAM(3); }
    if (IN(4)) { unsigned char* wsp = F.ws; asm volatile("" : "+s"(wsp)); { int t_ = threadIdx.x; asm volatile("" : "+v"(t_)); F.tid = t_; F.lane = t_ & 63; F.wave = __builtin_amdgcn_readfirstlane(t_ >> 6); } REP(4) lru_phase<true>(F); SEAM(4); }
    if (IN(5)) { unsigned char* wsp = F.ws; asm volatile("" : "+s"(wsp)); { int t_ = threadIdx.x; asm volatile("" : "+v"(t_)); F.tid = t_; F.lane = t_ & 63; F.wave = __builtin_amdgcn_readfirstlane(t_ >> 6); } REP(5) mix_phase(F); SEAM(5); }
    if (IN(6)) { unsigned char* wsp = F.ws; asm volatile("" : "+s"(wsp)); { int t_ = threadIdx.x; asm volatile("" : "+v"(t_)); F.tid = t_; F.lane = t_ & 63; F.wave = __builtin_amdgcn_readfirstlane(t_ >> 6); }
        pg8::Gemm g{(const u16*)(wsp + WS_MIX), (const u16*)(wsp + WS_WO), M_TOK, D_MODEL, D_MODEL}; pg8::StaticOrder S; S.init(M_TOK, D_MODEL, F.G, (int)blockIdx.x);
        pg8::EpiResid E{F.x(), F.out, MOD + 2048};
        REP(6) pg8::gemm_phase<pg8::EpiResid, pg8::StaticOrder, true, true, false>(F.lds, g, S, E);
        SEAM(6);
    }
    if (IN(7)) { unsigned char* wsp = F.ws; asm volatile("" : "+s"(wsp)); { int t_ = threadIdx.x; asm volatile("" : "+v"(t_)); F.tid = t_; F.lane = t_ & 63; F.wave = __builtin_amdgcn_readfirstlane(t_ >> 6); } REP(7) rownorm_phase<false>(F, F.out, F.norm2_g(), MOD + 3072, MOD + 4096, H); SEAM(7); }
    if (IN(8)) { unsigned char* wsp = F.ws; asm volatile("" : "+s"(wsp)); { int t_ = threadIdx.x; asm volatile("" : "+v"(t_)); F.tid = t_; F.lane = t_ & 63; F.wave = __builtin_amdgcn_readfirstlane(t_ >> 6); }
        pg8::Gemm g{H, (const u16*)(wsp + WS_WUP), M_TOK, N_UP, D_MODEL}; pg8::StaticOrder S; S.init(M_TOK, N_UP, F.G, (int)blockIdx.x);
        pg8::EpiFFN E{(u16*)(wsp + WS_ACT), (float*)(wsp + WS_RAW), F.ffn_conv_w(), F.ffn_conv_b(), (LAS float*)(F.lds + XB_OFF)};
        pg8::gemm_phase<pg8::EpiFFN, pg8::StaticOrder, true, true, false>(F.lds, g, S, E);
        SEAM(8);
    }
    if (IN(9)) { unsigned char* wsp = F.ws; asm volatile("" : "+s"(wsp)); { int t_ = threadIdx.x; asm volatile("" : "+v"(t_)); F.tid = t_; F.lane = t_ & 63; F.wave = __builtin_amdgcn_readfirstlane(t_ >> 6); }
        pg8::Gemm g{(const u16*)(wsp + WS_ACT), (const u16*)(wsp + WS_WDN), M_TOK, D_MODEL, D_FF}; pg8::StaticOrder S; S.init(M_TOK, D_MODEL, F.G, (int)blockIdx.x);
        { pg8::Unit u0, u1; int pm0 = -1; if (S.next(0, u0)) { pm0 = u0.pm; ffn_fixup(F, wsp, pm0); } if (S.next(1, u1) && u1.pm != pm0) ffn_fixup(F, wsp, u1.pm);
          for (int i = 2; ; ++i) { pg8::Unit ux; if (!S.next(i, ux)) break; ffn_fixup(F, wsp, ux.pm); }
          asm volatile("s_waitcnt vmcnt(0)" ::: "memory"); __syncthreads(); }
        pg8::EpiResid E{F.out, F.out, MOD + 5120};
        pg8::gemm_phase<pg8::EpiResid, pg8::StaticOrder, true, true, false>(F.lds, g, S, E);
    }
    if (hi - lo > 1 && hi == N_PHASES) {
        if (xb_ld(ctl + CW_BAR + XB_TMO) != 0u) { asm volatile("s_waitcnt vmcnt(0)" ::: "memory"); __syncthreads();
            for (size_t i = (size_t)blockIdx.x * NT + F.tid; i < (size_t)M_TOK * D_MODEL; i += (size_t)F.G * NT) F.out[i] = __builtin_nanf(""); }
    }
#undef IN
#undef MOD
#undef H
#undef SEAM
}

#ifndef MK_PER_PHASE
#define MK_PER_PHASE 0
#endif
extern "C" void kernel_launch(void* const* d_in, const int* in_sizes, int n_in, void* d_out, int out_size, void* d_ws, size_t ws_size, hipStream_t stream) {
    static int grid = 0;
    if (grid == 0) {
        if (n_in != 23 || in_sizes[0] != M_TOK * D_MODEL || out_size != M_TOK * D_MODEL || ws_size < WS_END) {
            fprintf(stderr, "kernel_launch: unexpected shapes (n_in %d, in0 %d, out %d, ws %zu); nothing launched\n", n_in, n_in > 0 ? in_sizes[0] : -1, out_size, ws_size); grid = -1; return; }
        int dev = 0, cus = 0;
        if (hipGetDevice(&dev) != hipSuccess || hipDeviceGetAttribute(&cus, hipDeviceAttributeMultiprocessorCount, dev) != hipSuccess) { grid = -1; return; }
        if (hipFuncSetAttribute((const void*)hymba_fwd, hipFuncAttributeMaxDynamicSharedMemorySize, LDS_BYTES) != hipSuccess) { fprintf(stderr, "kernel_launch: hipFuncSetAttribute failed\n"); grid = -1; return; }
        grid = cus;
    }
    if (grid < 0) return;
    (void)hipMemsetAsync((char*)d_ws + WS_CTL, 0, CTL_ZERO_BYTES, stream);
    Args a{};
    for (int i = 0; i < 23; ++i) a.in[i] = (const float*)d_in[i];
    a.out = (float*)d_out; a.ws = (unsigned char*)d_ws;
#if MK_PER_PHASE
    for (int p = 0; p < N_PHASES; ++p) { a.ph_lo = p; a.ph_hi = p + 1; hipLaunchKernelGGL(hymba_fwd, dim3(grid), dim3(NT), LDS_BYTES, stream, a); }
#else
    a.ph_lo = 0; a.ph_hi = N_PHASES; hipLaunchKernelGGL(hymba_fwd, dim3(grid), dim3(NT), LDS_BYTES, stream, a);
#endif
}
```

Measured before the change: 1.420 ms.

## Fold adaLN norms into GEMM epilogues and per-batch pre-scaled up-projection weights

Removes the separate mix phase and the second row-norm phase. The output-projection GEMM now applies the group RMS-norm ratios mid-K and in its epilogue, and writes the bf16 residual plus per-row sum-of-squares partials. The up-projection then uses per-batch weights pre-scaled by (1+scale) and norm gains, with precomputed bias and conv-bias terms, and applies the rstd in its epilogue. The ACT store is also issued per row instead of buffered. This drops two grid-wide barriers and two full activation passes, at the cost of extra weight-prep work, a bf16 residual base for the final add, and some numerical reordering.

```diff
diff --git a/kernel.hip b/kernel.hip
--- a/kernel.hip
+++ b/kernel.hip
@@ -37,6 +37,8 @@
     return v;
 }
 
+__device__ __forceinline__ int lane_id() { int l; asm volatile("v_mbcnt_lo_u32_b32 %0, -1, 0\n\tv_mbcnt_hi_u32_b32 %0, -1, %0" : "=v"(l)); return l; }
+
 namespace pg8 {
 constexpr int BM = 256, BK = 64, HALF = 128, HTB = HALF * BK * 2, STAGE_BYTES = 8 * HTB, NXCD = 8, WGM = 8;
 __host__ __device__ __forceinline__ int lds_byte(int r, int c) { const int st = (r >> 4) * 2 + (c >> 5), rr = r & 15, cc = c & 31, ob = rr * 64 + cc * 2; return st * 1024 + (ob ^ (((ob >> 9) & 1) << 5)); }
@@ -44,7 +46,7 @@
 __host__ __device__ __forceinline__ int perm32(int rho) { const int n = rho >> 4, i = rho & 15; return 8 * (i >> 2) + 4 * n + (i & 3); }
 
 struct Unit { int pm, pn; };
-struct Gemm { const u16* A; const u16* Bt; int M, N, K; };
+struct Gemm { const u16* A; const u16* Bt; int M, N, K; size_t bstride; };
 
 struct StaticOrder {
     int nM, nN, nwg, G, c;
@@ -65,8 +67,8 @@
 }
 
 template <class Epi, class Sched, bool ALIGN_EPI, bool SP2, bool F16>
-__device__ __forceinline__ void gemm_phase(LAS unsigned char* lds, const Gemm g, const Sched& S, const Epi& E) {
-    int tid_ = threadIdx.x; asm volatile("" : "+v"(tid_));
+__device__ __forceinline__ void gemm_phase(LAS unsigned char* lds, const Gemm g, const Sched& S, const Epi& E, int wave0) {
+    int tid_ = wave0 * 64 + lane_id(); asm volatile("" : "+v"(tid_));
     const int tid = tid_, wid = __builtin_amdgcn_readfirstlane(tid >> 6), lane = tid & 63, wr = wid >> 2, wc = wid & 3, fr = lane & 15, fq = lane >> 4;
     const int K = g.K, nt = K / BK;
     unsigned voffA, voffB;
@@ -102,7 +104,7 @@
 #pragma unroll
                 for (int n = 0; n < 2; ++n) acc[a][b][m][n] = (f32x4){0.f, 0.f, 0.f, 0.f};
     s16x8 At[4][2], B0[2][2], B1[2][2];
-    const char* cA = (const char*)g.A + (size_t)cur.pm * tstep; const char* cB = (const char*)g.Bt + (size_t)cur.pn * tstep;
+    const char* cA = (const char*)g.A + (size_t)cur.pm * tstep; const char* cB = (const char*)g.Bt + (size_t)cur.pn * tstep + (size_t)(cur.pm >> 5) * g.bstride;
     S.a_ready(cur);
     if constexpr (SP2) {
         PG8_STAGE(PG8_SB(0, 0), cB, voffB); PG8_STAGE(PG8_SB(0, 1), cB + hstep, voffB); PG8_STAGE(PG8_SA(0, 0), cA, voffA); PG8_STAGE(PG8_SA(0, 1), cA + hstep, voffA);
@@ -119,13 +121,14 @@
     }
     for (;;) {
         const bool has_next = S.next(ui + 1, nxt);
-        const char* nA = has_next ? (const char*)g.A + (size_t)nxt.pm * tstep : cA; const char* nB = has_next ? (const char*)g.Bt + (size_t)nxt.pn * tstep : cB;
+        const char* nA = has_next ? (const char*)g.A + (size_t)nxt.pm * tstep : cA; const char* nB = has_next ? (const char*)g.Bt + (size_t)nxt.pn * tstep + (size_t)(nxt.pm >> 5) * g.bstride : cB;
         for (int t = 0; t < nt; t += 2) {
             const bool last = (t == nt - 2);
             const char* a1 = cA + (size_t)(t + 1) * kstep;
             const char* a2 = last ? nA : cA + (size_t)(t + 2) * kstep; const char* b2 = last ? nB : cB + (size_t)(t + 2) * kstep;
             const char* a3 = a2 + kstep; const char* b3 = b2 + kstep;
             if (last && has_next) S.a_ready(nxt);
+            if constexpr (Epi::MIDK) { if (t == nt / 2) E.midk(acc, cur, wr, fr); }
             if constexpr (SP2) {
             PG8_LDB(B0, 0, 0); PG8_LDB(B1, 0, 1); PG8_SCHED; PG8_LDA(At, 0, 0); PG8_STAGE(PG8_SA(1, 1), a1 + hstep, voffA);
             PG8_WAIT_V(8); PG8_WAIT_L(0); PG8_BAR; PG8_MMA(0, 0, At, B0); PG8_MMA(0, 1, At, B1); PG8_BAR; PG8_SCHED;
@@ -184,7 +187,7 @@
 }
 
 struct EpiBf16 {
-    static constexpr bool PERM = true;
+    static constexpr bool PERM = true, MIDK = false;
     u16* O; int ldc;
     __device__ __forceinline__ void operator()(const f32x4 (&acc)[2][2][4][2], const Unit& u, int wr, int wc, int fr, int fq) const {
         const int row0 = u.pm * BM + wr * 64 + fr; const int col0 = u.pn * BM + wc * 32 + 8 * fq;
@@ -199,7 +202,7 @@
     }
 };
 struct EpiResid {
-    static constexpr bool PERM = false;
+    static constexpr bool PERM = false, MIDK = false;
     const float* base; float* out; const float* gate;
     __device__ __forceinline__ void operator()(const f32x4 (&acc)[2][2][4][2], const Unit& u, int wr, int wc, int fr, int fq) const {
         const int row0 = u.pm * BM + wr * 64 + fr, col0 = u.pn * BM + wc * 32 + 4 * fq;
@@ -221,7 +224,7 @@
     }
 };
 struct EpiInProj {
-    static constexpr bool PERM = true;
+    static constexpr bool PERM = true, MIDK = false;
     float* QF; u16* KB; u16* VT; u16* XR; u16* GG; float* KM; const float* gq; const float* gk;
     __device__ __forceinline__ void operator()(const f32x4 (&acc)[2][2][4][2], const Unit& u, int wr, int wc, int fr, int fq) const {
         const int type = u.pn >> 1, head = (u.pn & 1) * 4 + wc;
@@ -304,38 +307,54 @@
     return 0.f; }
 #define DPPF(old, x, ctrl) __builtin_bit_cast(float, __builtin_amdgcn_update_dpp(__builtin_bit_cast(int, (float)(old)), __builtin_bit_cast(int, (float)(x)), (ctrl), 0xf, 0xf, false))
 struct EpiFFN {
-    static constexpr bool PERM = true;
-    u16* ACT; float* RAW; const float* cw; const float* cb; LAS float* XB;
-    __device__ __forceinline__ void operator()(const f32x4 (&acc)[2][2][4][2], const Unit& u, int wr, int wc, int fr, int fq) const {
+    static constexpr bool PERM = true, MIDK = false;
+    u16* ACT; float* RAW; const float* cw; const float* CB2; LAS float* XB; const float* SSQX; const float* BIAS2;
+    __device__ __forceinline__ void operator()(const f32x4 (&acc)[2][2][4][2], const Unit& u, int wr, int wc, int fr_, int fq_) const {
+        int fr = fr_, fq = fq_; asm volatile("" : "+v"(fr), "+v"(fq));
         const int f0 = u.pn * 128 + wc * 32 + 8 * fq;
+        const int b = (u.pm * BM) / SEQ;
+        LAS float* R2S = XB + 2048;
+        { const int t = (wr * 4 + wc) * 64 + fq * 16 + fr;
+          if (t < 256) { const size_t row = (size_t)u.pm * BM + t;
+              const f32x4 s0 = *(const f32x4*)(SSQX + row * 16), s1 = *(const f32x4*)(SSQX + row * 16 + 4), s2 = *(const f32x4*)(SSQX + row * 16 + 8), s3 = *(const f32x4*)(SSQX + row * 16 + 12);
+              const float ss = (((s0[0] + s0[1]) + (s0[2] + s0[3])) + ((s1[0] + s1[1]) + (s1[2] + s1[3]))) + (((s2[0] + s2[1]) + (s2[2] + s2[3])) + ((s3[0] + s3[1]) + (s3[2] + s3[3])));
+              R2S[t] = 1.0f / sqrtf(ss * (1.0f / D_MODEL) + EPS); } }
+        asm volatile("s_waitcnt lgkmcnt(0)" ::: "memory"); __builtin_amdgcn_s_barrier(); asm volatile("" ::: "memory");
+#define R2(ai, m) (R2S[(ai) * HALF + wr * 64 + (m) * 16 + fr])
+#define BBP(kc, bj, n) (*(const f32x4*)(BIAS2 + ((size_t)(kc) * BATCH + b) * N_UP + (bj) * D_FF + f0 + 4 * (n)))
+#define BBV(bj, n) ((BBP(0, bj, n) + BBP(1, bj, n)) + (BBP(2, bj, n) + BBP(3, bj, n)))
+#define UPV(ai, bj, m, n) (acc[ai][bj][m][n] * r2v[ai][m])
         if (fr >= 14) {
 #pragma unroll
             for (int ai = 0; ai < 2; ++ai)
 #pragma unroll
                 for (int bj = 0; bj < 2; ++bj)
 #pragma unroll
-                    for (int n = 0; n < 2; ++n) *(LAS f32x4*)(XB + (((((ai * 2 + wr) * 4 + wc) * 2 + (fr - 14)) * 4 + fq) * 16 + (bj * 2 + n) * 4)) = acc[ai][bj][3][n];
+                    for (int n = 0; n < 2; ++n) *(LAS f32x4*)(XB + (((((ai * 2 + wr) * 4 + wc) * 2 + (fr - 14)) * 4 + fq) * 16 + (bj * 2 + n) * 4)) = acc[ai][bj][3][n] * R2(ai, 3);
         }
         if (wr == 1 && fr >= 14) {
 #pragma unroll
             for (int bj = 0; bj < 2; ++bj)
 #pragma unroll
-                for (int n = 0; n < 2; ++n) *(f32x4*)(RAW + ((size_t)u.pm * 4 + 2 + (fr - 14)) * N_UP + bj * D_FF + f0 + 4 * n) = acc[1][bj][3][n];
+                for (int n = 0; n < 2; ++n) *(f32x4*)(RAW + ((size_t)u.pm * 4 + 2 + (fr - 14)) * N_UP + bj * D_FF + f0 + 4 * n) = acc[1][bj][3][n] * R2(1, 3) + BBV(bj, n);
         }
         if (wr == 0 && fr < 2) {
 #pragma unroll
             for (int bj = 0; bj < 2; ++bj)
 #pragma unroll
-                for (int n = 0; n < 2; ++n) *(f32x4*)(RAW + ((size_t)u.pm * 4 + fr) * N_UP + bj * D_FF + f0 + 4 * n) = acc[0][bj][0][n];
+                for (int n = 0; n < 2; ++n) *(f32x4*)(RAW + ((size_t)u.pm * 4 + fr) * N_UP + bj * D_FF + f0 + 4 * n) = acc[0][bj][0][n] * R2(0, 0) + BBV(bj, n);
         }
         asm volatile("s_waitcnt lgkmcnt(0)" ::: "memory"); __builtin_amdgcn_s_barrier(); asm volatile("" ::: "memory");
-        unsigned pk[2][4][2][2];
 #pragma unroll
         for (int n = 0; n < 2; ++n) {
-            const f32x4 wg0 = *(const f32x4*)(cw + f0 + 4 * n), wg1 = *(const f32x4*)(cw + N_UP + f0 + 4 * n), wg2 = *(const f32x4*)(cw + 2 * N_UP + f0 + 4 * n), bg = *(const f32x4*)(cb + f0 + 4 * n);
-            const f32x4 wv0 = *(const f32x4*)(cw + D_FF + f0 + 4 * n), wv1 = *(const f32x4*)(cw + N_UP + D_FF + f0 + 4 * n), wv2 = *(const f32x4*)(cw + 2 * N_UP + D_FF + f0 + 4 * n), bv = *(const f32x4*)(cb + D_FF + f0 + 4 * n);
+            const f32x4 wg0 = *(const f32x4*)(cw + f0 + 4 * n), wg1 = *(const f32x4*)(cw + N_UP + f0 + 4 * n), wg2 = *(const f32x4*)(cw + 2 * N_UP + f0 + 4 * n);
+            const f32x4 wv0 = *(const f32x4*)(cw + D_FF + f0 + 4 * n), wv1 = *(const f32x4*)(cw + N_UP + D_FF + f0 + 4 * n), wv2 = *(const f32x4*)(cw + 2 * N_UP + D_FF + f0 + 4 * n);
+            const f32x4 bg = *(const f32x4*)(CB2 + (size_t)b * N_UP + f0 + 4 * n), bv = *(const f32x4*)(CB2 + (size_t)b * N_UP + D_FF + f0 + 4 * n);
 #pragma unroll
             for (int ai = 0; ai < 2; ++ai) {
+                float r2v[2][4];
+#pragma unroll
+                for (int m = 0; m < 4; ++m) r2v[ai][m] = R2(ai, m);
                 const bool hasprev = (wr == 1) || (ai == 1);
                 const int src = (wr == 1) ? (ai * 2 + 0) : ((ai - 1) * 2 + 1);
                 f32x4 t1g = (f32x4){0.f, 0.f, 0.f, 0.f}, t2g = t1g, t1v = t1g, t2v = t1g;
@@ -347,9 +366,9 @@
                 }
 #pragma unroll
                 for (int m = 0; m < 4; ++m) {
-                    const f32x4 xg = acc[ai][0][m][n], xv = acc[ai][1][m][n];
+                    const f32x4 xg = UPV(ai, 0, m, n), xv = UPV(ai, 1, m, n);
                     if (m > 0) {
-                        const f32x4 pg = acc[ai][0][m - 1][n], pv = acc[ai][1][m - 1][n];
+                        const f32x4 pg = UPV(ai, 0, m - 1, n), pv = UPV(ai, 1, m - 1, n);
 #pragma unroll
                         for (int i = 0; i < 4; ++i) { t1g[i] = DPPF(0.f, pg[i], 0x121); t2g[i] = DPPF(0.f, pg[i], 0x122); t1v[i] = DPPF(0.f, pv[i], 0x121); t2v[i] = DPPF(0.f, pv[i], 0x122); }
                     }
@@ -362,19 +381,82 @@
                         const float cv = ((wv0[i] * v2 + wv1[i] * v1) + wv2[i] * xv[i]) + bv[i];
                         o[i] = cg * sigmoidf_(cg) * cv;
                     }
-                    pk[ai][m][n][0] = cvt_pk_bf16(o[0], o[1]); pk[ai][m][n][1] = cvt_pk_bf16(o[2], o[3]);
+                    if (!(ai == 0 && m == 0 && wr == 0 && fr < 2)) { u32x2 w; w.x = cvt_pk_bf16(o[0], o[1]); w.y = cvt_pk_bf16(o[2], o[3]);
+                        *(u32x2*)(ACT + (size_t)(u.pm * BM + ai * HALF + wr * 64 + m * 16 + fr) * D_FF + f0 + 4 * n) = w; }
+                    __builtin_amdgcn_sched_barrier(0);
                 }
             }
         }
+    }
+};
+
+struct EpiOut {
+    static constexpr bool PERM = true, MIDK = true;
+    const float* base; u16* X1B; float* SSQX; const float* gate; const float* SSQL; const float* SSQA;
+    __device__ __forceinline__ void rstd(int row, float& rl, float& ra) const {
+        const f32x4 s0 = *(const f32x4*)(SSQL + (size_t)row * 8), s1 = *(const f32x4*)(SSQL + (size_t)row * 8 + 4);
+        const f32x4 t0 = *(const f32x4*)(SSQA + (size_t)row * 8), t1 = *(const f32x4*)(SSQA + (size_t)row * 8 + 4);
+        const float ssl = ((s0[0] + s0[1]) + (s0[2] + s0[3])) + ((s1[0] + s1[1]) + (s1[2] + s1[3]));
+        const float ssa = ((t0[0] + t0[1]) + (t0[2] + t0[3])) + ((t1[0] + t1[1]) + (t1[2] + t1[3]));
+        rl = 1.0f / sqrtf(ssl * (1.0f / AW) + EPS); ra = 1.0f / sqrtf(ssa * (1.0f / AW) + EPS);
+    }
+    __device__ __forceinline__ void midk(f32x4 (&acc)[2][2][4][2], const Unit& u, int wr, int fr) const {
 #pragma unroll
         for (int ai = 0; ai < 2; ++ai)
 #pragma unroll
-            for (int m = 0; m < 4; ++m) {
-                const int row = u.pm * BM + ai * HALF + wr * 64 + m * 16 + fr;
-                if (!(ai == 0 && m == 0 && wr == 0 && fr < 2)) {
-                    u32x4 w; w.x = pk[ai][m][0][0]; w.y = pk[ai][m][0][1]; w.z = pk[ai][m][1][0]; w.w = pk[ai][m][1][1];
-                    *(u32x4*)(ACT + (size_t)row * D_FF + f0) = w; }
-            }
+            for (int m = 0; m < 4; ++m) { float rl, ra; rstd(u.pm * BM + ai * HALF + wr * 64 + m * 16 + fr, rl, ra); const float ratio = rl / ra;
+#pragma unroll
+                for (int bj = 0; bj < 2; ++bj)
+#pragma unroll
+                    for (int n = 0; n < 2; ++n) acc[ai][bj][m][n] *= ratio; }
+    }
+    __device__ __forceinline__ void operator()(const f32x4 (&acc)[2][2][4][2], const Unit& u, int wr, int wc, int fr, int fq) const {
+        const int row0 = u.pm * BM + wr * 64 + fr, col0 = u.pn * BM + wc * 32 + 8 * fq;
+        const int b = (u.pm * BM) / SEQ;
+        f32x4 gv[2][2];
+#pragma unroll
+        for (int bj = 0; bj < 2; ++bj)
+#pragma unroll
+            for (int n = 0; n < 2; ++n) gv[bj][n] = *(const f32x4*)(gate + (size_t)b * N_MOD + col0 + bj * HALF + n * 4);
+#pragma unroll
+        for (int ai = 0; ai < 2; ++ai)
+#pragma unroll
+            for (int m = 0; m < 4; ++m) { const int row = row0 + ai * HALF + m * 16; const size_t off = (size_t)row * D_MODEL + col0;
+                float rl, ra; rstd(row, rl, ra);
+                float ss = 0.f;
+#pragma unroll
+                for (int bj = 0; bj < 2; ++bj) {
+                    const f32x4 x0 = *(const f32x4*)(base + off + bj * HALF) + gv[bj][0] * (acc[ai][bj][m][0] * ra);
+                    const f32x4 x1 = *(const f32x4*)(base + off + bj * HALF + 4) + gv[bj][1] * (acc[ai][bj][m][1] * ra);
+                    ss += ((x0[0] * x0[0] + x0[1] * x0[1]) + (x0[2] * x0[2] + x0[3] * x0[3])) + ((x1[0] * x1[0] + x1[1] * x1[1]) + (x1[2] * x1[2] + x1[3] * x1[3]));
+                    u32x4 w; w.x = cvt_pk_bf16(x0[0], x0[1]); w.y = cvt_pk_bf16(x0[2], x0[3]); w.z = cvt_pk_bf16(x1[0], x1[1]); w.w = cvt_pk_bf16(x1[2], x1[3]);
+                    *(u32x4*)(X1B + off + bj * HALF) = w; }
+                ss += __shfl_xor(ss, 16); ss += __shfl_xor(ss, 32);
+                if (fq == 0) SSQX[(size_t)row * 16 + u.pn * 4 + wc] = ss; }
+    }
+};
+
+struct EpiResidB {
+    static constexpr bool PERM = false, MIDK = false;
+    const u16* base; float* out; const float* gate;
+    __device__ __forceinline__ void operator()(const f32x4 (&acc)[2][2][4][2], const Unit& u, int wr, int wc, int fr, int fq) const {
+        const int row0 = u.pm * BM + wr * 64 + fr, col0 = u.pn * BM + wc * 32 + 4 * fq;
+        const int b = (u.pm * BM) / SEQ;
+        f32x4 gv[2][2];
+#pragma unroll
+        for (int bj = 0; bj < 2; ++bj)
+#pragma unroll
+            for (int n = 0; n < 2; ++n) gv[bj][n] = *(const f32x4*)(gate + (size_t)b * N_MOD + col0 + bj * HALF + n * 16);
+#pragma unroll
+        for (int ai = 0; ai < 2; ++ai)
+#pragma unroll
+            for (int m = 0; m < 4; ++m) { const size_t off = (size_t)(row0 + ai * HALF + m * 16) * D_MODEL + col0;
+#pragma unroll
+                for (int bj = 0; bj < 2; ++bj)
+#pragma unroll
+                    for (int n = 0; n < 2; ++n) { const u32x2 xw = *(const u32x2*)(base + off + bj * HALF + n * 16);
+                        const f32x4 bs = (f32x4){bf_lo(xw.x), bf_hi(xw.x), bf_lo(xw.y), bf_hi(xw.y)};
+                        *(f32x4*)(out + off + bj * HALF + n * 16) = bs + gv[bj][n] * acc[ai][bj][m][n]; } }
     }
 };
 }
@@ -396,18 +478,22 @@
 constexpr size_t WS_AGG = 28 * MiB;
 constexpr size_t WS_SSQL = 29 * MiB;
 constexpr size_t WS_SSQA = 30 * MiB;
-constexpr size_t WS_H = 32 * MiB;
-constexpr size_t WS_QF = 96 * MiB;
-constexpr size_t WS_KB = 160 * MiB;
-constexpr size_t WS_VT = 192 * MiB;
-constexpr size_t WS_XR = 224 * MiB;
-constexpr size_t WS_GG = 256 * MiB;
+constexpr size_t WS_H = 34 * MiB;
+constexpr size_t WS_QF = 98 * MiB;
+constexpr size_t WS_KB = 162 * MiB;
+constexpr size_t WS_VT = 194 * MiB;
+constexpr size_t WS_XR = 226 * MiB;
+constexpr size_t WS_GG = 258 * MiB;
 constexpr size_t WS_ATT = 288 * MiB;
 constexpr size_t WS_LRU = 320 * MiB;
 constexpr size_t WS_MIX = 352 * MiB;
-constexpr size_t WS_RAW = 96 * MiB;
+constexpr size_t WS_RAW = 98 * MiB;
 constexpr size_t WS_ACT = 272 * MiB;
-constexpr size_t WS_END = 448 * MiB;
+constexpr size_t WS_WUP4 = 448 * MiB;
+constexpr size_t WS_BIAS2 = 27 * MiB + 262144;
+constexpr size_t WS_CB2 = 27 * MiB + 786432;
+constexpr size_t WS_SSQX = 31 * MiB;
+constexpr size_t WS_END = 492 * MiB;
 constexpr int CW_BAR = 4096;
 
 constexpr int RING_BYTES = 131072;
@@ -449,10 +535,10 @@
     }
     nloc = mine > 0u ? mine : 1u; nx = cnt > 0u ? cnt : 1u;
 }
-__device__ __forceinline__ void xcd_barrier(const XcdBarrier& b) {
+__device__ __forceinline__ void xcd_barrier(const XcdBarrier& b, int tid) {
     asm volatile("s_waitcnt vmcnt(0)" ::: "memory");
     __syncthreads();
-    if (threadIdx.x == 0) {
+    if (tid == 0) {
         unsigned* bar = b.bar;
         __builtin_amdgcn_s_waitcnt(0);
         unsigned nloc = b.st[0], nx = b.st[1];
@@ -481,7 +567,7 @@
 struct Args { const float* in[23]; float* out; unsigned char* ws; int ph_lo, ph_hi; };
 struct Frame {
     LAS unsigned char* lds;
-    int tid, lane, wave, vcu, G;
+    int tid, lane, wave, vcu, G, wave0;
     const Args* pa;
     __device__ __forceinline__ const float* x() const { return pa->in[0]; }
     __device__ __forceinline__ const float* c() const { return pa->in[1]; }
@@ -511,10 +597,10 @@
 #define LDS_WAIT() asm volatile("s_waitcnt lgkmcnt(0)" ::: "memory")
 
 template <int MODE>
-__device__ __forceinline__ void p0_transpose_item(const float* W, int K, int N, u16* WT, LAS float* scr, int item, int lane) {
+__device__ __forceinline__ void p0_transpose_item(const float* W, int K, int N, u16* WT, LAS float* scr, int item, int lane, const float* kscale = nullptr) {
     const int nblk = N / 32, kb = item / nblk, nb = item % nblk, k0 = 64 * kb, n0 = 32 * nb;
 #pragma unroll 8
-    for (int i = 0; i < 32; ++i) { const int kk = 2 * i + (lane >> 5); scr[kk * 33 + (lane & 31)] = W[(size_t)(k0 + kk) * N + n0 + (lane & 31)]; }
+    for (int i = 0; i < 32; ++i) { const int kk = 2 * i + (lane >> 5); float w = W[(size_t)(k0 + kk) * N + n0 + (lane & 31)]; if (MODE == 3) w *= kscale[k0 + kk]; scr[kk * 33 + (lane & 31)] = w; }
     LDS_WAIT(); asm volatile("" ::: "memory");
     const int c = lane & 7;
 #pragma unroll
@@ -534,11 +620,11 @@
     for (int i = F.tid; i < BATCH * D_MODEL; i += NT) cl[i] = F.c()[i];
     __syncthreads();
     LAS float* scr = (LAS float*)(F.lds + F.wave * 16384);
-    const int gw = F.vcu * NWAVES + F.wave, NGW = F.G * NWAVES;
+    const int gw = F.wave * F.G + F.vcu, NGW = F.G * NWAVES;
     constexpr int I_MOD = N_MOD / 64;
-    constexpr int I_IN = (D_MODEL / 64) * (N_IN / 32), I_O = (D_MODEL / 64) * (D_MODEL / 32), I_UP = (D_MODEL / 64) * (N_UP / 32), I_DN = (D_FF / 64) * (D_MODEL / 32), I_L = 8 * 2;
-    constexpr int NITEMS = I_MOD + I_IN + I_O + I_UP + I_DN + 2 * I_L;
-    u16* WinT = (u16*)(wsp + WS_WIN); u16* WoT = (u16*)(wsp + WS_WO); u16* WupT = (u16*)(wsp + WS_WUP); u16* WdT = (u16*)(wsp + WS_WDN);
+    constexpr int I_IN = (D_MODEL / 64) * (N_IN / 32), I_O = (D_MODEL / 64) * (D_MODEL / 32), I_DN = (D_FF / 64) * (D_MODEL / 32), I_L = 8 * 2;
+    constexpr int NITEMS = I_MOD + I_IN + I_O + I_DN + 2 * I_L;
+    u16* WinT = (u16*)(wsp + WS_WIN); u16* WoT = (u16*)(wsp + WS_WO); u16* WdT = (u16*)(wsp + WS_WDN);
     u16* WaT = (u16*)(wsp + WS_WA); u16* WxT = (u16*)(wsp + WS_WX);
     float* MOD = (float*)(wsp + WS_MOD);
     for (int it = gw; it < NITEMS; it += NGW) {
@@ -554,12 +640,64 @@
             continue; }
         r -= I_MOD;
         if (r < I_IN) { p0_transpose_item<1>(F.w_in(), D_MODEL, N_IN, WinT, scr, r, F.lane); continue; } r -= I_IN;
-        if (r < I_O) { p0_transpose_item<0>(F.w_out(), D_MODEL, D_MODEL, WoT, scr, r, F.lane); continue; } r -= I_O;
-        if (r < I_UP) { p0_transpose_item<2>(F.w_up(), D_MODEL, N_UP, WupT, scr, r, F.lane); continue; } r -= I_UP;
+        if (r < I_O) { const int kb = r / (D_MODEL / 32); p0_transpose_item<3>(F.w_out(), D_MODEL, D_MODEL, WoT, scr, r, F.lane, (kb < 8 ? F.lru_out_g() : F.attn_out_g() - AW)); continue; } r -= I_O;
+
         if (r < I_DN) { p0_transpose_item<0>(F.w_down(), D_FF, D_MODEL, WdT, scr, r, F.lane); continue; } r -= I_DN;
         if (r < I_L) { const int h = r >> 1; p0_transpose_item<0>(F.lru_wa() + h * 4096, 64, 64, WaT + h * 4096, scr, r & 1, F.lane); continue; } r -= I_L;
         { const int h = r >> 1; p0_transpose_item<0>(F.lru_wx() + h * 4096, 64, 64, WxT + h * 4096, scr, r & 1, F.lane); }
     }
+}
+
+
+constexpr int SCL_OFF = RING_BYTES;
+__device__ __forceinline__ void p1_upweights(Frame& F, unsigned char* wsp) {
+    const float* MODp = (const float*)(wsp + WS_MOD);
+    LAS float* SC = (LAS float*)(F.lds + SCL_OFF);
+#define SHB(b) ((LAS float*)(F.lds + 16384 * (b) + 8448))
+    for (int i = F.tid; i < BATCH * D_MODEL; i += NT) { const int b = i >> 10, k = i & 1023; SC[i] = F.norm2_g()[k] * (1.0f + MODp[(size_t)b * N_MOD + 4096 + k]); SHB(b)[k] = MODp[(size_t)b * N_MOD + 3072 + k]; }
+    __syncthreads();
+    LAS float* scr = (LAS float*)(F.lds + F.wave * 16384);
+    u16* W4 = (u16*)(wsp + WS_WUP4); float* BIAS2 = (float*)(wsp + WS_BIAS2);
+    const float* W = F.w_up();
+    const int gw = F.wave * F.G + F.vcu, NGW = F.G * NWAVES, lane = F.lane;
+    for (int it = gw; it < 4 * (N_UP / 32); it += NGW) {
+        const int n0 = 32 * (it >> 2), kc = it & 3;
+        float bs0 = 0.f, bs1 = 0.f, bs2 = 0.f, bs3 = 0.f;
+#pragma unroll 1
+        for (int kb = 4 * kc; kb < 4 * kc + 4; ++kb) {
+            const int k0 = 64 * kb;
+#pragma unroll 8
+            for (int i = 0; i < 32; ++i) { const int kk = 2 * i + (lane >> 5); scr[kk * 33 + (lane & 31)] = W[(size_t)(k0 + kk) * N_UP + n0 + (lane & 31)]; }
+            LDS_WAIT(); asm volatile("" ::: "memory");
+            { const int n = lane & 31, kh = lane >> 5;
+#pragma unroll 8
+              for (int kk = 0; kk < 32; ++kk) { const float w = scr[(32 * kh + kk) * 33 + n]; const int k = k0 + 32 * kh + kk;
+                  bs0 += SHB(0)[k] * w; bs1 += SHB(1)[k] * w; bs2 += SHB(2)[k] * w; bs3 += SHB(3)[k] * w; } }
+            const int c = lane & 7;
+#pragma unroll
+            for (int j = 0; j < 4; ++j) { const int n = (lane >> 3) + 8 * j; const LAS float* s = scr + (8 * c) * 33 + n;
+                int nn = n0 + n; { const int bj = nn >= D_FF ? 1 : 0, f = nn - bj * D_FF; nn = 256 * (f >> 7) + 128 * bj + (f & 127); }
+                float wv[8];
+#pragma unroll
+                for (int e = 0; e < 8; ++e) wv[e] = s[e * 33];
+#pragma unroll
+                for (int b = 0; b < BATCH; ++b) { const LAS float* sc = SC + b * 1024 + k0 + 8 * c;
+                    u32x4 o; o.x = cvt_pk_bf16(wv[0] * sc[0], wv[1] * sc[1]); o.y = cvt_pk_bf16(wv[2] * sc[2], wv[3] * sc[3]); o.z = cvt_pk_bf16(wv[4] * sc[4], wv[5] * sc[5]); o.w = cvt_pk_bf16(wv[6] * sc[6], wv[7] * sc[7]);
+                    *(GAS u32x4*)(W4 + ((size_t)b * N_UP + nn) * D_MODEL + k0 + 8 * c) = o; } }
+            LDS_WAIT(); asm volatile("" ::: "memory");
+        }
+        bs0 += __shfl_xor(bs0, 32); bs1 += __shfl_xor(bs1, 32); bs2 += __shfl_xor(bs2, 32); bs3 += __shfl_xor(bs3, 32);
+        if (lane < 32) { float* bp = BIAS2 + (size_t)kc * BATCH * N_UP + n0 + lane; bp[0] = bs0; bp[N_UP] = bs1; bp[2 * N_UP] = bs2; bp[3 * N_UP] = bs3; }
+    }
+}
+
+
+__device__ __forceinline__ void cb2_prep(Frame& F, unsigned char* wsp) {
+    const float* BIAS2 = (const float*)(wsp + WS_BIAS2); float* CB2 = (float*)(wsp + WS_CB2);
+    const float* cw = F.ffn_conv_w(); const float* cb = F.ffn_conv_b();
+    for (int i = F.vcu * NT + F.tid; i < BATCH * N_UP; i += F.G * NT) { const int b = i / N_UP, col = i % N_UP;
+        const float bias = (BIAS2[(size_t)(0 * BATCH + b) * N_UP + col] + BIAS2[(size_t)(1 * BATCH + b) * N_UP + col]) + (BIAS2[(size_t)(2 * BATCH + b) * N_UP + col] + BIAS2[(size_t)(3 * BATCH + b) * N_UP + col]);
+        CB2[i] = cb[col] + ((cw[col] + cw[N_UP + col]) + cw[2 * N_UP + col]) * bias; }
 }
 
 template <bool F16>
@@ -625,7 +763,7 @@
 __device__ __forceinline__ void attn_item(Frame& F, int bh, int i, float c1, float c2) {
     unsigned char* wsp = F.ws; asm volatile("" : "+s"(wsp));
     const float* QF = (const float*)(wsp + WS_QF); const u16* KB = (const u16*)(wsp + WS_KB); const u16* VT = (const u16*)(wsp + WS_VT);
-    const float* KM = (const float*)(wsp + WS_KM); u16* ATT = (u16*)(wsp + WS_ATT); float* SSQA = (float*)(wsp + WS_SSQA);
+    const float* KM = (const float*)(wsp + WS_KM); u16* ATT = (u16*)(wsp + WS_MIX); float* SSQA = (float*)(wsp + WS_SSQA);
     LAS u16* QS = (LAS u16*)(F.lds + AL_QS); LAS u16* SLOT = (LAS u16*)(F.lds + AL_SLOT); LAS float* LSL = (LAS float*)(F.lds + AL_LSL);
     LAS float* KMS = (LAS float*)(F.lds + AL_KMS); LAS u16* LIST = (LAS u16*)(F.lds + AL_LIST); LAS int* CNT = (LAS int*)(F.lds + AL_CNT);
     const int tid = F.tid, lane = F.lane, wave = F.wave, hi = lane >> 5, l31 = lane & 31;
@@ -728,7 +866,7 @@
         for (int it = 0; it < 4; ++it) { const int c = lane + 64 * it, row = c >> 3, ch = c & 7;
             const u32x4 w = *(const LAS u32x4*)(QS + (32 * wave + row) * 64 + 8 * ch);
             const size_t tok = (size_t)b * SEQ + (size_t)i * BLK + 32 * wave + row;
-            *(GAS u32x4*)(ATT + tok * AW + h * HD + 8 * ch) = w;
+            *(GAS u32x4*)(ATT + tok * D_MODEL + AW + h * HD + 8 * ch) = w;
             float ss = bf_lo(w.x) * bf_lo(w.x) + bf_hi(w.x) * bf_hi(w.x) + bf_lo(w.y) * bf_lo(w.y) + bf_hi(w.y) * bf_hi(w.y) + bf_lo(w.z) * bf_lo(w.z) + bf_hi(w.z) * bf_hi(w.z) + bf_lo(w.w) * bf_lo(w.w) + bf_hi(w.w) * bf_hi(w.w);
             ss += __shfl_xor(ss, 1); ss += __shfl_xor(ss, 2); ss += __shfl_xor(ss, 4);
             if (ch == 0) SSQA[tok * NHEAD + h] = ss; }
@@ -760,7 +898,7 @@
     unsigned char* wsp = F.ws; asm volatile("" : "+s"(wsp));
     const u16* XR = (const u16*)(wsp + WS_XR); const u16* GG = (const u16*)(wsp + WS_GG);
     const u16* WaT = (const u16*)(wsp + WS_WA); const u16* WxT = (const u16*)(wsp + WS_WX);
-    float* AGG = (float*)(wsp + WS_AGG); u16* LRU = (u16*)(wsp + WS_LRU); float* SSQL = (float*)(wsp + WS_SSQL);
+    float* AGG = (float*)(wsp + WS_AGG); u16* LRU = (u16*)(wsp + WS_MIX); float* SSQL = (float*)(wsp + WS_SSQL);
     const int lane = F.lane, hd = F.wave, hi = lane >> 5, j = lane & 31;
     LAS float* CW = (LAS float*)(F.lds + LL_CW + hd * 1280);
     for (int u = lane; u < 320; u += 64) CW[u] = (u < 256) ? F.lru_conv_w()[(u >> 6) * AW + hd * HD + (u & 63)] : F.lru_conv_b()[hd * HD + (u - 256)];
@@ -852,7 +990,7 @@
 #pragma unroll
                     for (int e = 0; e < 4; ++e) { const int r = 4 * g + e; hh = av[r] * hh + uv[r]; const float o = hh * aG[r]; ssacc[r] += o * o;
                         const size_t tok = (size_t)b * SEQ + t0 + crow(r, hi);
-                        LRU[tok * AW + hd * HD + 32 * ct + j] = (u16)(cvt_pk_bf16(o, 0.f) & 0xffffu); } }
+                        LRU[tok * D_MODEL + hd * HD + 32 * ct + j] = (u16)(cvt_pk_bf16(o, 0.f) & 0xffffu); } }
             }
         }
         if (FINAL) {
@@ -924,7 +1062,7 @@
     extern __shared__ __attribute__((aligned(16))) unsigned char lds_raw[];
     Frame F;
     F.lds = (LAS unsigned char*)lds_raw;
-    F.tid = threadIdx.x; F.lane = F.tid & 63; F.wave = __builtin_amdgcn_readfirstlane(F.tid >> 6);
+    F.tid = threadIdx.x; F.lane = F.tid & 63; F.wave = __builtin_amdgcn_readfirstlane(F.tid >> 6); F.wave0 = F.wave;
     F.G = gridDim.x; { const int bx = blockIdx.x; F.vcu = (F.G % 8 == 0) ? (bx % 8) * (F.G / 8) + bx / 8 : bx; }
     F.pa = &args;
     F.out = args.out; F.ws = args.ws;
@@ -943,41 +1081,39 @@
 #define DUP_MASK 0
 #endif
 #define REP(k) _Pragma("unroll 1") for (int rep_ = 0; rep_ < 1 + ((DUP_MASK >> (k)) & 1); ++rep_)
-#define SEAM(k) do { if (IN(k) && IN((k) + 1)) xcd_barrier(bar); } while (0)
+#define SEAM(k) do { if (IN(k) && IN((k) + 1)) xcd_barrier(bar, F.wave0 * 64 + lane_id()); } while (0)
 #define MOD ((float*)(wsp + WS_MOD))
 #define H ((u16*)(wsp + WS_H))
 
-    if (IN(0)) { unsigned char* wsp = F.ws; asm volatile("" : "+s"(wsp)); { int t_ = threadIdx.x; asm volatile("" : "+v"(t_)); F.tid = t_; F.lane = t_ & 63; F.wave = __builtin_amdgcn_readfirstlane(t_ >> 6); } REP(0) p0_prologue(F); SEAM(0); }
-    if (IN(1)) { unsigned char* wsp = F.ws; asm volatile("" : "+s"(wsp)); { int t_ = threadIdx.x; asm volatile("" : "+v"(t_)); F.tid = t_; F.lane = t_ & 63; F.wave = __builtin_amdgcn_readfirstlane(t_ >> 6); } REP(1) rownorm_phase<true>(F, F.x(), F.norm1_g(), MOD + 0, MOD + 1024, H); SEAM(1); }
-    if (IN(2)) { unsigned char* wsp = F.ws; asm volatile("" : "+s"(wsp)); { int t_ = threadIdx.x; asm volatile("" : "+v"(t_)); F.tid = t_; F.lane = t_ & 63; F.wave = __builtin_amdgcn_readfirstlane(t_ >> 6); }
-        pg8::Gemm g{H, (const u16*)(wsp + WS_WIN), M_TOK, N_IN, D_MODEL}; pg8::StaticOrder S; S.init(M_TOK, N_IN, F.G, (int)blockIdx.x);
+    if (IN(0)) { unsigned char* wsp = F.ws; asm volatile("" : "+s"(wsp)); { int t_ = F.wave0 * 64 + lane_id(); asm volatile("" : "+v"(t_)); F.tid = t_; F.lane = t_ & 63; F.wave = __builtin_amdgcn_readfirstlane(t_ >> 6); } REP(0) p0_prologue(F); SEAM(0); }
+    if (IN(1)) { unsigned char* wsp = F.ws; asm volatile("" : "+s"(wsp)); { int t_ = F.wave0 * 64 + lane_id(); asm volatile("" : "+v"(t_)); F.tid = t_; F.lane = t_ & 63; F.wave = __builtin_amdgcn_readfirstlane(t_ >> 6); } REP(1) { p1_upweights(F, wsp); rownorm_phase<true>(F, F.x(), F.norm1_g(), MOD + 0, MOD + 1024, H); } SEAM(1); }
+    if (IN(2)) { unsigned char* wsp = F.ws; asm volatile("" : "+s"(wsp)); { int t_ = F.wave0 * 64 + lane_id(); asm volatile("" : "+v"(t_)); F.tid = t_; F.lane = t_ & 63; F.wave = __builtin_amdgcn_readfirstlane(t_ >> 6); }
+        pg8::Gemm g{H, (const u16*)(wsp + WS_WIN), M_TOK, N_IN, D_MODEL, 0}; pg8::StaticOrder S; S.init(M_TOK, N_IN, F.G, (int)blockIdx.x);
         pg8::EpiInProj E{(float*)(wsp + WS_QF), (u16*)(wsp + WS_KB), (u16*)(wsp + WS_VT), (u16*)(wsp + WS_XR), (u16*)(wsp + WS_GG), (float*)(wsp + WS_KM), F.q_norm_g(), F.k_norm_g()};
-        REP(2) pg8::gemm_phase<pg8::EpiInProj, pg8::StaticOrder, true, true, true>(F.lds, g, S, E);
+        REP(2) pg8::gemm_phase<pg8::EpiInProj, pg8::StaticOrder, true, true, true>(F.lds, g, S, E, F.wave0);
         SEAM(2);
     }
-    if (IN(3)) { unsigned char* wsp = F.ws; asm volatile("" : "+s"(wsp)); { int t_ = threadIdx.x; asm volatile("" : "+v"(t_)); F.tid = t_; F.lane = t_ & 63; F.wave = __builtin_amdgcn_readfirstlane(t_ >> 6); } REP(3) attn_phase(F); REP(13) lru_phase<false>(F); SEAM(3); }
-    if (IN(4)) { unsigned char* wsp = F.ws; asm volatile("" : "+s"(wsp)); { int t_ = threadIdx.x; asm volatile("" : "+v"(t_)); F.tid = t_; F.lane = t_ & 63; F.wave = __builtin_amdgcn_readfirstlane(t_ >> 6); } REP(4) lru_phase<true>(F); SEAM(4); }
-    if (IN(5)) { unsigned char* wsp = F.ws; asm volatile("" : "+s"(wsp)); { int t_ = threadIdx.x; asm volatile("" : "+v"(t_)); F.tid = t_; F.lane = t_ & 63; F.wave = __builtin_amdgcn_readfirstlane(t_ >> 6); } REP(5) mix_phase(F); SEAM(5); }
-    if (IN(6)) { unsigned char* wsp = F.ws; asm volatile("" : "+s"(wsp)); { int t_ = threadIdx.x; asm volatile("" : "+v"(t_)); F.tid = t_; F.lane = t_ & 63; F.wave = __builtin_amdgcn_readfirstlane(t_ >> 6); }
-        pg8::Gemm g{(const u16*)(wsp + WS_MIX), (const u16*)(wsp + WS_WO), M_TOK, D_MODEL, D_MODEL}; pg8::StaticOrder S; S.init(M_TOK, D_MODEL, F.G, (int)blockIdx.x);
-        pg8::EpiResid E{F.x(), F.out, MOD + 2048};
-        REP(6) pg8::gemm_phase<pg8::EpiResid, pg8::StaticOrder, true, true, false>(F.lds, g, S, E);
-        SEAM(6);
-    }
-    if (IN(7)) { unsigned char* wsp = F.ws; asm volatile("" : "+s"(wsp)); { int t_ = threadIdx.x; asm volatile("" : "+v"(t_)); F.tid = t_; F.lane = t_ & 63; F.wave = __builtin_amdgcn_readfirstlane(t_ >> 6); } REP(7) rownorm_phase<false>(F, F.out, F.norm2_g(), MOD + 3072, MOD + 4096, H); SEAM(7); }
-    if (IN(8)) { unsigned char* wsp = F.ws; asm volatile("" : "+s"(wsp)); { int t_ = threadIdx.x; asm volatile("" : "+v"(t_)); F.tid = t_; F.lane = t_ & 63; F.wave = __builtin_amdgcn_readfirstlane(t_ >> 6); }
-        pg8::Gemm g{H, (const u16*)(wsp + WS_WUP), M_TOK, N_UP, D_MODEL}; pg8::StaticOrder S; S.init(M_TOK, N_UP, F.G, (int)blockIdx.x);
-        pg8::EpiFFN E{(u16*)(wsp + WS_ACT), (float*)(wsp + WS_RAW), F.ffn_conv_w(), F.ffn_conv_b(), (LAS float*)(F.lds + XB_OFF)};
-        pg8::gemm_phase<pg8::EpiFFN, pg8::StaticOrder, true, true, false>(F.lds, g, S, E);
+    if (IN(3)) { unsigned char* wsp = F.ws; asm volatile("" : "+s"(wsp)); { int t_ = F.wave0 * 64 + lane_id(); asm volatile("" : "+v"(t_)); F.tid = t_; F.lane = t_ & 63; F.wave = __builtin_amdgcn_readfirstlane(t_ >> 6); } cb2_prep(F, wsp); REP(3) attn_phase(F); REP(13) lru_phase<false>(F); SEAM(3); }
+    if (IN(4)) { unsigned char* wsp = F.ws; asm volatile("" : "+s"(wsp)); { int t_ = F.wave0 * 64 + lane_id(); asm volatile("" : "+v"(t_)); F.tid = t_; F.lane = t_ & 63; F.wave = __builtin_amdgcn_readfirstlane(t_ >> 6); } REP(4) lru_phase<true>(F); if (IN(4) && IN(6)) xcd_barrier(bar, F.wave0 * 64 + lane_id()); }
+    if (IN(6)) { unsigned char* wsp = F.ws; asm volatile("" : "+s"(wsp)); { int t_ = F.wave0 * 64 + lane_id(); asm volatile("" : "+v"(t_)); F.tid = t_; F.lane = t_ & 63; F.wave = __builtin_amdgcn_readfirstlane(t_ >> 6); }
+        pg8::Gemm g{(const u16*)(wsp + WS_MIX), (const u16*)(wsp + WS_WO), M_TOK, D_MODEL, D_MODEL, 0}; pg8::StaticOrder S; S.init(M_TOK, D_MODEL, F.G, (int)blockIdx.x);
+        pg8::EpiOut E{F.x(), H, (float*)(wsp + WS_SSQX), MOD + 2048, (const float*)(wsp + WS_SSQL), (const float*)(wsp + WS_SSQA)};
+        REP(6) pg8::gemm_phase<pg8::EpiOut, pg8::StaticOrder, true, true, false>(F.lds, g, S, E, F.wave0);
+        if (IN(6) && IN(8)) xcd_barrier(bar, F.wave0 * 64 + lane_id());
+    }
+    if (IN(8)) { unsigned char* wsp = F.ws; asm volatile("" : "+s"(wsp)); { int t_ = F.wave0 * 64 + lane_id(); asm volatile("" : "+v"(t_)); F.tid = t_; F.lane = t_ & 63; F.wave = __builtin_amdgcn_readfirstlane(t_ >> 6); }
+        pg8::Gemm g{H, (const u16*)(wsp + WS_WUP4), M_TOK, N_UP, D_MODEL, (size_t)N_UP * D_MODEL * 2}; pg8::StaticOrder S; S.init(M_TOK, N_UP, F.G, (int)blockIdx.x);
+        pg8::EpiFFN E{(u16*)(wsp + WS_ACT), (float*)(wsp + WS_RAW), F.ffn_conv_w(), (const float*)(wsp + WS_CB2), (LAS float*)(F.lds + XB_OFF), (const float*)(wsp + WS_SSQX), (const float*)(wsp + WS_BIAS2)};
+        REP(8) pg8::gemm_phase<pg8::EpiFFN, pg8::StaticOrder, true, true, false>(F.lds, g, S, E, F.wave0);
         SEAM(8);
     }
-    if (IN(9)) { unsigned char* wsp = F.ws; asm volatile("" : "+s"(wsp)); { int t_ = threadIdx.x; asm volatile("" : "+v"(t_)); F.tid = t_; F.lane = t_ & 63; F.wave = __builtin_amdgcn_readfirstlane(t_ >> 6); }
-        pg8::Gemm g{(const u16*)(wsp + WS_ACT), (const u16*)(wsp + WS_WDN), M_TOK, D_MODEL, D_FF}; pg8::StaticOrder S; S.init(M_TOK, D_MODEL, F.G, (int)blockIdx.x);
+    if (IN(9)) { unsigned char* wsp = F.ws; asm volatile("" : "+s"(wsp)); { int t_ = F.wave0 * 64 + lane_id(); asm volatile("" : "+v"(t_)); F.tid = t_; F.lane = t_ & 63; F.wave = __builtin_amdgcn_readfirstlane(t_ >> 6); }
+        pg8::Gemm g{(const u16*)(wsp + WS_ACT), (const u16*)(wsp + WS_WDN), M_TOK, D_MODEL, D_FF, 0}; pg8::StaticOrder S; S.init(M_TOK, D_MODEL, F.G, (int)blockIdx.x);
         { pg8::Unit u0, u1; int pm0 = -1; if (S.next(0, u0)) { pm0 = u0.pm; ffn_fixup(F, wsp, pm0); } if (S.next(1, u1) && u1.pm != pm0) ffn_fixup(F, wsp, u1.pm);
           for (int i = 2; ; ++i) { pg8::Unit ux; if (!S.next(i, ux)) break; ffn_fixup(F, wsp, ux.pm); }
           asm volatile("s_waitcnt vmcnt(0)" ::: "memory"); __syncthreads(); }
-        pg8::EpiResid E{F.out, F.out, MOD + 5120};
-        pg8::gemm_phase<pg8::EpiResid, pg8::StaticOrder, true, true, false>(F.lds, g, S, E);
+        pg8::EpiResidB E{H, F.out, MOD + 5120};
+        pg8::gemm_phase<pg8::EpiResidB, pg8::StaticOrder, true, true, false>(F.lds, g, S, E, F.wave0);
     }
     if (hi - lo > 1 && hi == N_PHASES) {
         if (xb_ld(ctl + CW_BAR + XB_TMO) != 0u) { asm volatile("s_waitcnt vmcnt(0)" ::: "memory"); __syncthreads();
```

New measurement: 1.366 ms. 1.04x faster.
